# Performance work log

Hardware: AMD Instinct MI355X
Metric: run time of the kernel (lower is better)

Reference implementation:

```python
"""One streaming inference step of a 4-layer hybrid encoder trunk (Hawk RG-LRU layers, then YOCO-style chunk-band attention layers that share one K/V), run for two request groups with the same weights.

Per-layer pattern (DEPTH=4): [RG-LRU + SwiGLU] x2, then the shared K/V is projected once from RMSNorm of the residual stream,
then [chunk-band attention with relative-position bias + SwiGLU] x2. Every sub-layer is pre-RMSNorm with adaLN shift/scale/gate
from a per-sequence conditioning vector c. One final RMSNorm.

Inputs:
  x_prompt (BATCH, SEQ, D_MODEL)       first SEQ frames of BATCH new streams (positions 0..SEQ-1)
  x_sample (DEC_BATCH, DEC_SEQ, D_MODEL) next frames of DEC_BATCH running streams (positions PAST_LEN..)
  c_prompt (BATCH, D_MODEL), c_sample (DEC_BATCH, D_MODEL) conditioning vectors
  state_conv (N_A_LAYERS, DEC_BATCH, CONV_W-1, D_RNN) last 3 conv-input rows of each RG-LRU layer
  state_rnn  (N_A_LAYERS, DEC_BATCH, D_RNN)            RG-LRU hidden state of each RG-LRU layer
  cache_k, cache_v (DEC_BATCH, min(LEFT, PAST_LEN), N_HEADS, HEAD_DIM) newest shared K/V rows (band buffer)
  followed by the weights.
Output tuple:
  (y_prompt (BATCH, SEQ, D_MODEL),
   y_sample (DEC_BATCH, DEC_SEQ, D_MODEL),
   conv_prompt (N_A_LAYERS, BATCH, CONV_W-1, D_RNN), rnn_prompt (N_A_LAYERS, BATCH, D_RNN),
   k_prompt, v_prompt (BATCH, min(LEFT, SEQ), N_HEADS, HEAD_DIM)    band rows the prompt leaves,
   conv_sample (N_A_LAYERS, DEC_BATCH, CONV_W-1, D_RNN), rnn_sample (N_A_LAYERS, DEC_BATCH, D_RNN),
   k_sample, v_sample (DEC_BATCH, DEC_SEQ, N_HEADS, HEAD_DIM)      new K/V rows of the sample frames)
"""
import jax, jax.numpy as jnp
from jax import lax

D_MODEL = 2048
BATCH = 16
SEQ = 2048
DEPTH = 4
DEC_BATCH = 32
DEC_SEQ = 64
PAST_LEN = 2048

CHUNK = 64
N_A_LAYERS = DEPTH // 2
N_B_LAYERS = DEPTH - N_A_LAYERS
D_RNN = D_MODEL
RG_BLOCKS = 8
RG_BLOCK_W = D_RNN // RG_BLOCKS
CONV_W = 4
RG_C = 8.0
N_HEADS = 16
HEAD_DIM = D_MODEL // N_HEADS
LEFT_CHUNKS = 8
LEFT = LEFT_CHUNKS * CHUNK
BAND = LEFT + CHUNK
REL_CLIP = 128
D_FF = ((8 * D_MODEL // 3 + 255) // 256) * 256
EPS = 1e-6


def _rms_norm(x, g):
    xf = x.astype(jnp.float32)
    y = xf * lax.rsqrt(jnp.mean(xf * xf, axis=-1, keepdims=True) + EPS)
    return (y * g.astype(jnp.float32)).astype(x.dtype)


def _modulate(x, shift, scale):
    return x * (1 + scale[:, None, :]) + shift[:, None, :]


def _causal_conv(x, prev, w, b):
    if prev is None:
        prev = jnp.zeros((x.shape[0], CONV_W - 1, x.shape[2]), x.dtype)
    xp = jnp.concatenate([prev.astype(x.dtype), x], axis=1)
    S = x.shape[1]
    y = b + xp[:, 0:S] * w[0]
    for k in range(1, CONV_W):
        y = y + xp[:, k:k + S] * w[k]
    return y, xp[:, -(CONV_W - 1):]


def _lru_combine(left, right):
    a1, b1 = left
    a2, b2 = right
    return a1 * a2, a2 * b1 + b2


def _rg_lru(x, h0, w_a, b_a, w_i, b_i, lam, pos0):
    B, S, C = x.shape
    xb = x.reshape(B, S, RG_BLOCKS, RG_BLOCK_W)
    r = jax.nn.sigmoid(jnp.einsum('bsni,nij->bsnj', xb, w_a).reshape(B, S, C) + b_a)
    i = jax.nn.sigmoid(jnp.einsum('bsni,nij->bsnj', xb, w_i).reshape(B, S, C) + b_i)
    log_a = -RG_C * r.astype(jnp.float32) * jax.nn.softplus(-lam.astype(jnp.float32))
    a = jnp.exp(log_a)
    mult = jnp.sqrt(-jnp.expm1(2.0 * log_a))
    pos = pos0 + jnp.arange(S)
    mult = jnp.where((pos == 0)[None, :, None], 1.0, mult)
    u = mult * (i * x).astype(jnp.float32)
    a_cum, h = lax.associative_scan(_lru_combine, (a, u), axis=1)
    if h0 is not None:
        h = h + a_cum * h0.astype(jnp.float32)[:, None, :]
    return h.astype(x.dtype), h[:, -1]


def _recurrent_block(xn, conv_prev, h0, p, a, pos0):
    gate = jax.nn.gelu(xn @ p['rg_w_gate'][a])
    xb = xn @ p['rg_w_in'][a]
    xc, conv_new = _causal_conv(xb, conv_prev, p['rg_conv_w'][a], p['rg_conv_b'][a])
    h, h_last = _rg_lru(xc, h0, p['rg_w_a'][a], p['rg_b_a'][a], p['rg_w_i'][a], p['rg_b_i'][a],
                        p['rg_lambda'][a], pos0)
    return (h * gate) @ p['rg_w_out'][a], conv_new, h_last


def _band_attention(q, k_new, v_new, k_past, v_past, rel_table):
    B, S, H, Dh = q.shape
    n_chunks = -(-S // CHUNK)
    s_pad = n_chunks * CHUNK
    if k_past is not None:
        k_past = k_past[:, -LEFT:]
        v_past = v_past[:, -LEFT:]
    n_past = 0 if k_past is None else k_past.shape[1]

    def assemble(new, past):
        parts = [jnp.zeros((B, LEFT - n_past, H, Dh), new.dtype)]
        if past is not None:
            parts.append(past.astype(new.dtype))
        parts += [new, jnp.zeros((B, s_pad - S, H, Dh), new.dtype)]
        return jnp.concatenate(parts, axis=1)

    k_full = assemble(k_new, k_past)
    v_full = assemble(v_new, v_past)
    rows = jnp.arange(LEFT + s_pad)
    valid = (rows >= LEFT - n_past) & (rows < LEFT + S)
    q_blocks = jnp.pad(q, ((0, 0), (0, s_pad - S), (0, 0), (0, 0)))
    q_blocks = q_blocks.reshape(B, n_chunks, CHUNK, H, Dh).transpose(1, 0, 2, 3, 4)
    qi = jnp.arange(CHUNK)[:, None]
    kj = jnp.arange(BAND)[None, :]
    rel_idx = jnp.clip(LEFT + qi - kj, -REL_CLIP, REL_CLIP) + REL_CLIP
    bias = rel_table[rel_idx].astype(jnp.float32).transpose(2, 0, 1)
    scale = HEAD_DIM ** -0.5

    def one_chunk(args):
        qb, c = args
        start = c * CHUNK
        kb = lax.dynamic_slice_in_dim(k_full, start, BAND, axis=1)
        vb = lax.dynamic_slice_in_dim(v_full, start, BAND, axis=1)
        vmask = lax.dynamic_slice_in_dim(valid, start, BAND, axis=0)
        s = jnp.einsum('bqhd,bkhd->bhqk', qb, kb).astype(jnp.float32) * scale + bias
        s = jnp.where(vmask, s, -1e30)
        pr = jax.nn.softmax(s, axis=-1).astype(vb.dtype)
        return jnp.einsum('bhqk,bkhd->bqhd', pr, vb)

    out = lax.map(one_chunk, (q_blocks, jnp.arange(n_chunks)))
    return out.transpose(1, 0, 2, 3, 4).reshape(B, s_pad, H, Dh)[:, :S]


def _trunk(x, c, pos0, conv_state, rnn_state, k_cache, v_cache, p):
    B, S, _ = x.shape
    cs = jax.nn.silu(c)
    conv_out, rnn_out = [], []
    k_new = None
    v_new = None
    for layer in range(DEPTH):
        mod = cs @ p['ada_w'][layer] + p['ada_b'][layer]
        sh1, sc1, g1, sh2, sc2, g2 = jnp.split(mod, 6, axis=-1)
        if layer == N_A_LAYERS:
            kvn = _rms_norm(x, p['g_kv'])
            k_new = (kvn @ p['w_k']).reshape(B, S, N_HEADS, HEAD_DIM)
            v_new = (kvn @ p['w_v']).reshape(B, S, N_HEADS, HEAD_DIM)
        hn = _modulate(_rms_norm(x, p['g_mix'][layer]), sh1, sc1)
        if layer < N_A_LAYERS:
            cp = None if conv_state is None else conv_state[layer]
            h0 = None if rnn_state is None else rnn_state[layer]
            out, cst, hst = _recurrent_block(hn, cp, h0, p, layer, pos0)
            conv_out.append(cst)
            rnn_out.append(hst)
        else:
            bl = layer - N_A_LAYERS
            q = (hn @ p['w_q'][bl]).reshape(B, S, N_HEADS, HEAD_DIM)
            o = _band_attention(q, k_new, v_new, k_cache, v_cache, p['rel_bias'][bl])
            out = o.reshape(B, S, N_HEADS * HEAD_DIM) @ p['w_o'][bl]
        x = x + g1[:, None, :] * out
        hf = _modulate(_rms_norm(x, p['g_ffn'][layer]), sh2, sc2)
        ff = (jax.nn.silu(hf @ p['ffn_w1'][layer]) * (hf @ p['ffn_w3'][layer])) @ p['ffn_w2'][layer]
        x = x + g2[:, None, :] * ff
    y = _rms_norm(x, p['g_final'])
    return y, jnp.stack(conv_out), jnp.stack(rnn_out), k_new, v_new


def setup_inputs(seed: int = 0) -> dict:
    key = jax.random.key(seed)
    ks = iter(jax.random.split(key, 40))
    f32 = jnp.float32

    def nrm(shape, scale):
        return jax.random.normal(next(ks), shape, f32) * scale

    D = D_MODEL
    HHD = N_HEADS * HEAD_DIM
    l_cache = min(LEFT, PAST_LEN)
    u = jax.random.uniform(next(ks), (N_A_LAYERS, D_RNN), f32, 0.9, 0.999)
    a0 = u ** (1.0 / RG_C)
    rg_lambda = jnp.log(a0) - jnp.log1p(-a0)
    return {
        'x_prompt': nrm((BATCH, SEQ, D), 1.0),
        'x_sample': nrm((DEC_BATCH, DEC_SEQ, D), 1.0),
        'c_prompt': nrm((BATCH, D), 1.0),
        'c_sample': nrm((DEC_BATCH, D), 1.0),
        'state_conv': nrm((N_A_LAYERS, DEC_BATCH, CONV_W - 1, D_RNN), 1.0),
        'state_rnn': nrm((N_A_LAYERS, DEC_BATCH, D_RNN), 0.5),
        'cache_k': nrm((DEC_BATCH, l_cache, N_HEADS, HEAD_DIM), 1.0),
        'cache_v': nrm((DEC_BATCH, l_cache, N_HEADS, HEAD_DIM), 1.0),
        'ada_w': nrm((DEPTH, D, 6 * D), D ** -0.5),
        'ada_b': nrm((DEPTH, 6 * D), 0.02),
        'g_mix': 1.0 + nrm((DEPTH, D), 0.02),
        'g_ffn': 1.0 + nrm((DEPTH, D), 0.02),
        'rg_w_in': nrm((N_A_LAYERS, D, D_RNN), D ** -0.5),
        'rg_w_gate': nrm((N_A_LAYERS, D, D_RNN), D ** -0.5),
        'rg_conv_w': nrm((N_A_LAYERS, CONV_W, D_RNN), CONV_W ** -0.5),
        'rg_conv_b': nrm((N_A_LAYERS, D_RNN), 0.02),
        'rg_w_a': nrm((N_A_LAYERS, RG_BLOCKS, RG_BLOCK_W, RG_BLOCK_W), RG_BLOCK_W ** -0.5),
        'rg_b_a': nrm((N_A_LAYERS, D_RNN), 0.02),
        'rg_w_i': nrm((N_A_LAYERS, RG_BLOCKS, RG_BLOCK_W, RG_BLOCK_W), RG_BLOCK_W ** -0.5),
        'rg_b_i': nrm((N_A_LAYERS, D_RNN), 0.02),
        'rg_lambda': rg_lambda,
        'rg_w_out': nrm((N_A_LAYERS, D_RNN, D), D_RNN ** -0.5),
        'g_kv': 1.0 + nrm((D,), 0.02),
        'w_k': nrm((D, HHD), D ** -0.5),
        'w_v': nrm((D, HHD), D ** -0.5),
        'w_q': nrm((N_B_LAYERS, D, HHD), D ** -0.5),
        'w_o': nrm((N_B_LAYERS, HHD, D), HHD ** -0.5),
        'rel_bias': nrm((N_B_LAYERS, 2 * REL_CLIP + 1, N_HEADS), 0.5),
        'ffn_w1': nrm((DEPTH, D, D_FF), D ** -0.5),
        'ffn_w3': nrm((DEPTH, D, D_FF), D ** -0.5),
        'ffn_w2': nrm((DEPTH, D_FF, D), D_FF ** -0.5),
        'g_final': 1.0 + nrm((D,), 0.02),
    }


def reference(x_prompt, x_sample, c_prompt, c_sample, state_conv, state_rnn, cache_k, cache_v,
              ada_w, ada_b, g_mix, g_ffn, rg_w_in, rg_w_gate, rg_conv_w, rg_conv_b, rg_w_a, rg_b_a,
              rg_w_i, rg_b_i, rg_lambda, rg_w_out, g_kv, w_k, w_v, w_q, w_o, rel_bias,
              ffn_w1, ffn_w3, ffn_w2, g_final):
    p = {
        'ada_w': ada_w, 'ada_b': ada_b, 'g_mix': g_mix, 'g_ffn': g_ffn,
        'rg_w_in': rg_w_in, 'rg_w_gate': rg_w_gate, 'rg_conv_w': rg_conv_w, 'rg_conv_b': rg_conv_b,
        'rg_w_a': rg_w_a, 'rg_b_a': rg_b_a, 'rg_w_i': rg_w_i, 'rg_b_i': rg_b_i,
        'rg_lambda': rg_lambda, 'rg_w_out': rg_w_out, 'g_kv': g_kv, 'w_k': w_k, 'w_v': w_v,
        'w_q': w_q, 'w_o': w_o, 'rel_bias': rel_bias,
        'ffn_w1': ffn_w1, 'ffn_w3': ffn_w3, 'ffn_w2': ffn_w2, 'g_final': g_final,
    }
    y_prompt, conv_prompt, rnn_prompt, k_p, v_p = _trunk(x_prompt, c_prompt, 0, None, None, None, None, p)
    keep = min(LEFT, x_prompt.shape[1])
    k_prompt = k_p[:, -keep:]
    v_prompt = v_p[:, -keep:]
    y_sample, conv_sample, rnn_sample, k_sample, v_sample = _trunk(
        x_sample, c_sample, PAST_LEN, state_conv, state_rnn, cache_k, cache_v, p)
    return (y_prompt, y_sample, conv_prompt, rnn_prompt, k_prompt, v_prompt,
            conv_sample, rnn_sample, k_sample, v_sample)
```

## Files before the change

kernel.hip:

```cpp
#include <hip/hip_runtime.h>
#include <cstdio>
#include <cstdint>

typedef unsigned short bf16_t;
typedef short bf16x8 __attribute__((ext_vector_type(8)));
typedef float f32x4 __attribute__((ext_vector_type(4)));
typedef float f32x2 __attribute__((ext_vector_type(2)));
typedef unsigned u32x2 __attribute__((ext_vector_type(2)));
typedef unsigned u32x4 __attribute__((ext_vector_type(4)));
#define LAS __attribute__((address_space(3)))

constexpr int D = 2048, DFF = 5632, NH = 16, HD = 128;
constexpr int PB = 16, PS = 2048, SB = 32, SS = 64;
constexpr int TP = PB * PS;
constexpr int TS = SB * SS;
constexpr int T = TP + TS;
constexpr int NBB = PB + SB;
constexpr int MODW = 6 * D;
constexpr int LEFT = 512, BAND = 576, RELC = 128;
constexpr float EPS = 1e-6f;

constexpr size_t O_Y = 0;
constexpr int XPITCH = 2 * 2048;
constexpr size_t O_CONVP = (size_t)T * D;
constexpr size_t O_RNNP = O_CONVP + 2 * PB * 3 * D;
constexpr size_t O_KP = O_RNNP + 2 * PB * D;
constexpr size_t O_VP = O_KP + (size_t)PB * LEFT * D;
constexpr size_t O_CONVS = O_VP + (size_t)PB * LEFT * D;
constexpr size_t O_RNNS = O_CONVS + 2 * SB * 3 * D;
constexpr size_t O_KS = O_RNNS + 2 * SB * D;
constexpr size_t O_VS = O_KS + (size_t)SB * SS * D;
constexpr size_t O_END = O_VS + (size_t)SB * SS * D;
static_assert(O_END == 114032640, "output size");

constexpr size_t MiB = 1u << 20;
constexpr size_t WS_CTL = 0, CTL_ZERO_BYTES = 1 * MiB;
constexpr size_t WS_MOD = 1 * MiB;
constexpr size_t WS_WGI = 10 * MiB;
constexpr size_t WS_WRGO = 42 * MiB;
constexpr size_t WS_WAI = 58 * MiB;
constexpr size_t WS_WKV = 62 * MiB;
constexpr size_t WS_WQ = 78 * MiB;
constexpr size_t WS_WO = 94 * MiB;
constexpr size_t WS_W13 = 110 * MiB;
constexpr size_t WS_W2 = 286 * MiB;
constexpr size_t WS_HN = 374 * MiB;
constexpr size_t WS_BA = 510 * MiB;
constexpr size_t WS_BB = 646 * MiB;
constexpr size_t WS_BC = 782 * MiB;
constexpr size_t WS_HID = 918 * MiB;
constexpr size_t WS_KS = 1292 * MiB;
constexpr size_t WS_VS = 1364 * MiB;
constexpr size_t WS_SSQ = 1454 * MiB;
constexpr size_t SSQ_BYTES = 9 * (size_t)34816 * 8;
constexpr size_t WS_GM = 1438 * MiB;
constexpr size_t WS_SHW = 1442 * MiB;
constexpr size_t SHW_GI = 0, SHW_Q = 2 * 48 * 4096, SHW_13 = SHW_Q + 2 * 48 * 2048;
constexpr size_t WS_END = 1458 * MiB;
constexpr int EPI_LDS_OFF = 139264 + 2048, EPI_LDS_HALF = 6144;
constexpr int CW_BAR = 4096;

__device__ __forceinline__ float bf2f(bf16_t b) { return __uint_as_float(((unsigned)b) << 16); }
__device__ __forceinline__ unsigned f2bf(float f) { unsigned u = __float_as_uint(f); return (u + 0x7fffu + ((u >> 16) & 1u)) >> 16; }
__device__ __forceinline__ unsigned pk2(float lo, float hi) { return f2bf(lo) | (f2bf(hi) << 16); }
__device__ __forceinline__ int row_bb(int m) { return m < TP ? (m >> 11) : PB + ((m - TP) >> 6); }
__device__ __forceinline__ float fast_sigmoid(float x) { return __builtin_amdgcn_rcpf(1.0f + __expf(-x)); }
__device__ __forceinline__ f32x4 sigmoid4(const f32x4& x) { const f32x4 t = x * (-1.4426950408889634f); f32x4 e; e[0] = __builtin_amdgcn_exp2f(t[0]); e[1] = __builtin_amdgcn_exp2f(t[1]); e[2] = __builtin_amdgcn_exp2f(t[2]); e[3] = __builtin_amdgcn_exp2f(t[3]);
    const f32x4 d = e + 1.0f; f32x4 s; s[0] = __builtin_amdgcn_rcpf(d[0]); s[1] = __builtin_amdgcn_rcpf(d[1]); s[2] = __builtin_amdgcn_rcpf(d[2]); s[3] = __builtin_amdgcn_rcpf(d[3]); return s; }
__device__ __forceinline__ f32x4 gelu_tanh4(const f32x4& x) { const f32x4 u = (x * x * 0.044715f + 1.0f) * x * 1.5957691216057308f; return x * sigmoid4(u); }
__device__ __forceinline__ float gelu_tanh_fast(float x) { const float u = 1.5957691216057308f * (x + 0.044715f * x * x * x); return x * __builtin_amdgcn_rcpf(1.0f + __expf(-u)); }
#define LDS_WAIT() asm volatile("s_waitcnt lgkmcnt(0)" ::: "memory")
#define VM_WAIT() asm volatile("s_waitcnt vmcnt(0)" ::: "memory")

namespace pg8 {
#define PG8_LAS __attribute__((address_space(3)))
typedef unsigned short bf16_t;
typedef short bf16x8 __attribute__((ext_vector_type(8)));
typedef float f32x4 __attribute__((ext_vector_type(4)));
typedef unsigned u32x4 __attribute__((ext_vector_type(4)));
constexpr int BM = 256, BK = 64, HALF = 128, HTB = HALF * BK * 2  , STAGE_BYTES = 8 * HTB, NXCD = 8, WGM = 8;

__host__ __device__ __forceinline__ int lds_byte(int r, int c) { const int st = (r >> 4) * 2 + (c >> 5), rr = r & 15, cc = c & 31, ob = rr * 64 + cc * 2; return st * 1024 + (ob ^ (((ob >> 9) & 1) << 5)); }
__host__ __device__ __forceinline__ void stage_rc(int b, int& R, int& C) { const int st = b / 1024, sb = b % 1024, swz = sb ^ (((sb >> 9) & 1) << 5); R = (st >> 1) * 16 + swz / 64; C = (st & 1) * 32 + (swz % 64) / 2; }
__host__ __device__ __forceinline__ int perm32(int rho) { const int n = rho >> 4, i = rho & 15; return 8 * (i >> 2) + 4 * n + (i & 3); }

struct Unit { int pm, pn; };
struct Gemm { const bf16_t* A; const bf16_t* Bt; int M, N, K; };

template <int WG  > struct StaticOrderT {
    int nM, nN, nwg, G, c;
    __host__ __device__ void init(int M, int N, int G_, int c_) { nM = M / BM; nN = N / BM; nwg = nM * nN; G = G_; c = c_; }
    __host__ __device__ bool next(int i, Unit& u) const {
        const long L = (long)i * G + c; if (L >= nwg) return false;
        int wgid = (int)L; { const int q = nwg / NXCD, r = nwg % NXCD, xcd = wgid % NXCD, off = wgid / NXCD; wgid = (xcd < r ? xcd * (q + 1) : r * (q + 1) + (xcd - r) * q) + off; }
        const int nig = WG * nN, gid = wgid / nig, fm = gid * WG, gsz = (nM - fm) < WG ? (nM - fm) : WG;
        u.pm = fm + ((wgid % nig) % gsz); u.pn = (wgid % nig) / gsz; return true;
    }
    __device__ __forceinline__ void a_ready(const Unit&) const {}
    __device__ __forceinline__ void done(const Unit&) const {}
};
typedef StaticOrderT<WGM> StaticOrder;
#ifndef WG_GI
#define WG_GI 4
#endif
#ifndef WG_KV
#define WG_KV 4
#endif
#ifndef WG_Q
#define WG_Q 4
#endif
#ifndef WG_F13
#define WG_F13 4
#endif
#ifndef WG_R
#define WG_R 4
#endif
#ifndef WG_F2
#define WG_F2 4
#endif
typedef StaticOrderT<WG_GI> ORD_GI; typedef StaticOrderT<WG_KV> ORD_KV; typedef StaticOrderT<WG_Q> ORD_Q; typedef StaticOrderT<WG_F13> ORD_F13; typedef StaticOrderT<WG_R> ORD_R; typedef StaticOrderT<WG_F2> ORD_F2;
__device__ __forceinline__ unsigned cvt_pk_bf16(float lo, float hi) { unsigned r; asm volatile("v_cvt_pk_bf16_f32 %0, %1, %2" : "=v"(r) : "v"(lo), "v"(hi)); return r; }
typedef unsigned long long ssq_t;
constexpr float SSQ_SCALE = 65536.0f;
__device__ __forceinline__ ssq_t ssq_fix(float s) { return (ssq_t)(s * SSQ_SCALE + 0.5f); }
__device__ __forceinline__ float rstd_of(ssq_t ssq) { return __builtin_amdgcn_rsqf((float)ssq * (1.0f / (SSQ_SCALE * D)) + EPS); }
__device__ __forceinline__ void dma1k(const void* gsrc_lane, PG8_LAS unsigned char* dst_wave) { __builtin_amdgcn_global_load_lds((const unsigned*)gsrc_lane, (PG8_LAS unsigned*)dst_wave, 16, 0, 0); }
__device__ __forceinline__ void prefetch_norm(PG8_LAS unsigned char* area, const ssq_t* ssq, const float* shw, int shw_pitch, int pm, int pn, int wid, int lane) {
    if (wid < 2) dma1k(ssq + (size_t)pm * BM + wid * 128 + 2 * lane, area + wid * 1024);
    else if (wid < 6 && shw) { const int k = wid - 2, bb = row_bb(pm * BM + (k >> 1) * HALF + (k & 1) * 64); dma1k(shw + (size_t)bb * shw_pitch + pn * BM + 4 * lane, area + 2048 + k * 1024); }
}
__device__ __forceinline__ ssq_t lds_ssq(PG8_LAS unsigned char* area, int lrow) { return *(const PG8_LAS ssq_t*)(area + lrow * 8); }
__device__ __forceinline__ f32x4 lds_shw(PG8_LAS unsigned char* area, int k, int lcol) { return *(const PG8_LAS f32x4*)(area + 2048 + k * 1024 + lcol * 4); }
__device__ __forceinline__ u32x4 pack8(const f32x4& v0, const f32x4& v1) { u32x4 w; w.x = cvt_pk_bf16(v0[0], v0[1]); w.y = cvt_pk_bf16(v0[2], v0[3]); w.z = cvt_pk_bf16(v1[0], v1[1]); w.w = cvt_pk_bf16(v1[2], v1[3]); return w; }
__device__ __forceinline__ float sq4(const f32x4& o) { return (o[0] * o[0] + o[1] * o[1]) + (o[2] * o[2] + o[3] * o[3]); }

__device__ __forceinline__ void unpack8(const u32x4& w, f32x4& lo, f32x4& hi) {
    lo[0] = __uint_as_float(w.x << 16); lo[1] = __uint_as_float(w.x & 0xffff0000u); lo[2] = __uint_as_float(w.y << 16); lo[3] = __uint_as_float(w.y & 0xffff0000u);
    hi[0] = __uint_as_float(w.z << 16); hi[1] = __uint_as_float(w.z & 0xffff0000u); hi[2] = __uint_as_float(w.w << 16); hi[3] = __uint_as_float(w.w & 0xffff0000u); }
__device__ __forceinline__ void resid_body(const f32x4 (&acc)[2][2][4][2], int row0  , int col0  , int fq,
                                           bf16_t* __restrict__ x, const float* __restrict__ gvec, bf16_t* __restrict__ xg, const float* __restrict__ gm, bf16_t* __restrict__ xkv, const float* __restrict__ gkv, ssq_t* __restrict__ ssq) {
#pragma unroll
    for (int ai = 0; ai < 2; ++ai) { const int bb = row_bb(row0 + ai * HALF);
        f32x4 g[2][2], q[2][2]; u32x4 xw[4][2];
#pragma unroll
        for (int bj = 0; bj < 2; ++bj)
#pragma unroll
            for (int n = 0; n < 2; ++n) { g[bj][n] = *(const f32x4*)(gvec + (size_t)bb * MODW + col0 + bj * HALF + 4 * n); q[bj][n] = xg ? *(const f32x4*)(gm + (size_t)bb * D + col0 + bj * HALF + 4 * n) : (f32x4){0.f, 0.f, 0.f, 0.f}; }
#pragma unroll
        for (int m = 0; m < 4; ++m)
#pragma unroll
            for (int bj = 0; bj < 2; ++bj) xw[m][bj] = *(const u32x4*)(x + (size_t)(row0 + ai * HALF + m * 16) * XPITCH + col0 + bj * HALF);
        asm volatile("s_waitcnt vmcnt(0)" ::: "memory");
#pragma unroll
        for (int m = 0; m < 4; ++m) { const int row = row0 + ai * HALF + m * 16; float s = 0.f;
#pragma unroll
            for (int bj = 0; bj < 2; ++bj) { f32x4 o0, o1; unpack8(xw[m][bj], o0, o1); o0 = o0 + g[bj][0] * acc[ai][bj][m][0]; o1 = o1 + g[bj][1] * acc[ai][bj][m][1];
                const u32x4 pw = pack8(o0, o1); *(u32x4*)(x + (size_t)row * XPITCH + col0 + bj * HALF) = pw;
                unpack8(pw, o0, o1);
                s += sq4(o0) + sq4(o1);
                if (xg) *(u32x4*)(xg + (size_t)row * D + col0 + bj * HALF) = pack8(o0 * q[bj][0], o1 * q[bj][1]);
                if (xkv) *(u32x4*)(xkv + (size_t)row * D + col0 + bj * HALF) = pack8(o0 * *(const f32x4*)(gkv + col0 + bj * HALF), o1 * *(const f32x4*)(gkv + col0 + bj * HALF + 4)); }
            s += __int_as_float(__builtin_amdgcn_ds_swizzle(__float_as_int(s), 0x401f));
            { auto r2 = __builtin_amdgcn_permlane32_swap(__float_as_uint(s), __float_as_uint(s), false, false); s = __uint_as_float(r2[0]) + __uint_as_float(r2[1]); }
            if (fq == 0) __hip_atomic_fetch_add(ssq + row, ssq_fix(s), __ATOMIC_RELAXED, __HIP_MEMORY_SCOPE_AGENT); }
    }
}
struct EpiResidP {
    static constexpr bool PERM = true, AFTER_DRAIN = false;
    bf16_t* x; const float* gvec;
    bf16_t* xg; const float* gm;
    bf16_t* xkv; const float* gkv;
    ssq_t* ssq;
    __device__ __forceinline__ void prefetch(PG8_LAS unsigned char*, const Unit&, int, int) const {}
    __device__ __forceinline__ void operator()(const f32x4 (&acc)[2][2][4][2], const Unit& u, int wr, int wc, int fr, int fq, PG8_LAS unsigned char*) const {
        resid_body(acc, u.pm * BM + wr * 64 + fr, u.pn * BM + wc * 32 + 8 * fq, fq, x, gvec, xg, gm, xkv, gkv, ssq);
    }
};
__device__ __forceinline__ void gatein_body(const f32x4 (&acc)[2][2][4][2], int row0, int n0  , bool isx, bf16_t* __restrict__ gate, bf16_t* __restrict__ xb, float* __restrict__ convp, float* __restrict__ convs,
                                            PG8_LAS unsigned char* area, int lrow0  , int lcol0  , int wr) {
    const int col0 = n0 - (isx ? D : 0);
    ssq_t rs[2][4]; f32x4 sh[2][2][2];
#pragma unroll
    for (int ai = 0; ai < 2; ++ai) {
#pragma unroll
        for (int m = 0; m < 4; ++m) rs[ai][m] = lds_ssq(area, lrow0 + ai * HALF + m * 16);
#pragma unroll
        for (int bj = 0; bj < 2; ++bj)
#pragma unroll
            for (int n = 0; n < 2; ++n) sh[ai][bj][n] = lds_shw(area, ai * 2 + wr, lcol0 + bj * HALF + 4 * n); }
#pragma unroll
    for (int ai = 0; ai < 2; ++ai)
#pragma unroll
        for (int m = 0; m < 4; ++m) { const int row = row0 + ai * HALF + m * 16; const float r = rstd_of(rs[ai][m]);
            float* cdst = nullptr;
            if (isx) { if (row < TP) { const int b = row >> 11, t = row & (PS - 1); if (t >= PS - 3) cdst = convp + ((size_t)b * 3 + (t - (PS - 3))) * D; }
                       else { const int mm = row - TP, b = mm >> 6, t = mm & (SS - 1); if (t >= SS - 3) cdst = convs + ((size_t)b * 3 + (t - (SS - 3))) * D; } }
#pragma unroll
            for (int bj = 0; bj < 2; ++bj) { f32x4 v0 = acc[ai][bj][m][0] * r + sh[ai][bj][0], v1 = acc[ai][bj][m][1] * r + sh[ai][bj][1]; const int c = col0 + bj * HALF;
                if (!isx) {
                    v0 = gelu_tanh4(v0); v1 = gelu_tanh4(v1);
                    *(u32x4*)(gate + (size_t)row * D + c) = pack8(v0, v1);
                } else {
                    *(u32x4*)(xb + (size_t)row * D + c) = pack8(v0, v1);
                    if (cdst) { *(f32x4*)(cdst + c) = v0; *(f32x4*)(cdst + c + 4) = v1; }
                } } }
}
struct EpiGateInP {
    static constexpr bool PERM = true, AFTER_DRAIN = false;
    bf16_t* gate; bf16_t* xb; float* convp; float* convs; const ssq_t* ssq; const float* shw;
    __device__ __forceinline__ void prefetch(PG8_LAS unsigned char* area, const Unit& u, int wid, int lane) const { prefetch_norm(area, ssq, shw, 2 * D, u.pm, u.pn, wid, lane); }
    __device__ __forceinline__ void operator()(const f32x4 (&acc)[2][2][4][2], const Unit& u, int wr, int wc, int fr, int fq, PG8_LAS unsigned char* area) const {
        gatein_body(acc, u.pm * BM + wr * 64 + fr, u.pn * BM + wc * 32 + 8 * fq, u.pn >= 8, gate, xb, convp, convs, area, wr * 64 + fr, wc * 32 + 8 * fq, wr);
    }
};
__device__ __forceinline__ void ffn13_body(const f32x4 (&acc)[2][2][4][2], int row0, int hcol0, bf16_t* __restrict__ hid, PG8_LAS unsigned char* area, int lrow0, int lcol0, int wr) {
    ssq_t rs[2][4]; f32x4 sh[2][2][2];
#pragma unroll
    for (int ai = 0; ai < 2; ++ai) {
#pragma unroll
        for (int m = 0; m < 4; ++m) rs[ai][m] = lds_ssq(area, lrow0 + ai * HALF + m * 16);
#pragma unroll
        for (int bj = 0; bj < 2; ++bj)
#pragma unroll
            for (int n = 0; n < 2; ++n) sh[ai][bj][n] = lds_shw(area, ai * 2 + wr, lcol0 + bj * HALF + 4 * n); }
#pragma unroll
    for (int ai = 0; ai < 2; ++ai)
#pragma unroll
        for (int m = 0; m < 4; ++m) { const int row = row0 + ai * HALF + m * 16; const float r = rstd_of(rs[ai][m]);
            const f32x4 a0 = acc[ai][0][m][0] * r + sh[ai][0][0], a1 = acc[ai][0][m][1] * r + sh[ai][0][1], b0 = acc[ai][1][m][0] * r + sh[ai][1][0], b1 = acc[ai][1][m][1] * r + sh[ai][1][1];
            const f32x4 h0 = a0 * sigmoid4(a0) * b0, h1 = a1 * sigmoid4(a1) * b1;
            *(u32x4*)(hid + (size_t)row * DFF + hcol0) = pack8(h0, h1); }
}
struct EpiFfn13P {
    static constexpr bool PERM = true, AFTER_DRAIN = false;
    bf16_t* hid; const ssq_t* ssq; const float* shw;
    __device__ __forceinline__ void prefetch(PG8_LAS unsigned char* area, const Unit& u, int wid, int lane) const { prefetch_norm(area, ssq, shw, 2 * DFF, u.pm, u.pn, wid, lane); }
    __device__ __forceinline__ void operator()(const f32x4 (&acc)[2][2][4][2], const Unit& u, int wr, int wc, int fr, int fq, PG8_LAS unsigned char* area) const {
        ffn13_body(acc, u.pm * BM + wr * 64 + fr, u.pn * HALF + wc * 32 + 8 * fq, hid, area, wr * 64 + fr, wc * 32 + 8 * fq, wr);
    }
};
__device__ __forceinline__ void kv_body(const f32x4 (&acc)[2][2][4][2], int row0, int col0, bool isv, bf16_t* __restrict__ kvp  , bf16_t* __restrict__ kvs  , float* __restrict__ out, PG8_LAS unsigned char* area, int lrow0) {
    ssq_t rs[2][4];
#pragma unroll
    for (int ai = 0; ai < 2; ++ai)
#pragma unroll
        for (int m = 0; m < 4; ++m) rs[ai][m] = lds_ssq(area, lrow0 + ai * HALF + m * 16);
#pragma unroll
    for (int ai = 0; ai < 2; ++ai)
#pragma unroll
        for (int m = 0; m < 4; ++m) { const int row = row0 + ai * HALF + m * 16; const float r = rstd_of(rs[ai][m]);
            float* fdst = nullptr; bf16_t* dst;
            if (row < TP) { const int b = row >> 11, t = row & (PS - 1); dst = kvp + (size_t)row * D; if (t >= PS - LEFT) fdst = out + (isv ? O_VP : O_KP) + ((size_t)b * LEFT + (t - (PS - LEFT))) * D; }
            else { const int mm = row - TP, b = mm >> 6, t = mm & (SS - 1); dst = kvs + ((size_t)b * BAND + LEFT + t) * D; fdst = out + (isv ? O_VS : O_KS) + (size_t)mm * D; }
#pragma unroll
            for (int bj = 0; bj < 2; ++bj) { const f32x4 v0 = acc[ai][bj][m][0] * r, v1 = acc[ai][bj][m][1] * r; const int c = col0 + bj * HALF;
                *(u32x4*)(dst + c) = pack8(v0, v1);
                if (fdst) { *(f32x4*)(fdst + c) = v0; *(f32x4*)(fdst + c + 4) = v1; } } }
}
struct EpiKVP {
    static constexpr bool PERM = true, AFTER_DRAIN = false;
    bf16_t* kb; bf16_t* vb; bf16_t* ks; bf16_t* vs; float* out; const ssq_t* ssq;
    __device__ __forceinline__ void prefetch(PG8_LAS unsigned char* area, const Unit& u, int wid, int lane) const { prefetch_norm(area, ssq, nullptr, 0, u.pm, u.pn, wid, lane); }
    __device__ __forceinline__ void operator()(const f32x4 (&acc)[2][2][4][2], const Unit& u, int wr, int wc, int fr, int fq, PG8_LAS unsigned char* area) const {
        const bool isv = u.pn >= 8;
        kv_body(acc, u.pm * BM + wr * 64 + fr, (isv ? u.pn - 8 : u.pn) * BM + wc * 32 + 8 * fq, isv, isv ? vb : kb, isv ? vs : ks, out, area, wr * 64 + fr);
    }
};
__device__ __forceinline__ void q_body(const f32x4 (&acc)[2][2][4][2], int row0, int col0, bf16_t* __restrict__ q, PG8_LAS unsigned char* area, int lrow0, int lcol0, int wr) {
    ssq_t rs[2][4]; f32x4 sh[2][2][2];
#pragma unroll
    for (int ai = 0; ai < 2; ++ai) {
#pragma unroll
        for (int m = 0; m < 4; ++m) rs[ai][m] = lds_ssq(area, lrow0 + ai * HALF + m * 16);
#pragma unroll
        for (int bj = 0; bj < 2; ++bj)
#pragma unroll
            for (int n = 0; n < 2; ++n) sh[ai][bj][n] = lds_shw(area, ai * 2 + wr, lcol0 + bj * HALF + 4 * n); }
#pragma unroll
    for (int ai = 0; ai < 2; ++ai)
#pragma unroll
        for (int m = 0; m < 4; ++m) { const int row = row0 + ai * HALF + m * 16; const float r = rstd_of(rs[ai][m]);
#pragma unroll
            for (int bj = 0; bj < 2; ++bj) *(u32x4*)(q + (size_t)row * D + col0 + bj * HALF) = pack8(acc[ai][bj][m][0] * r + sh[ai][bj][0], acc[ai][bj][m][1] * r + sh[ai][bj][1]); }
}
struct EpiQP {
    static constexpr bool PERM = true, AFTER_DRAIN = false;
    bf16_t* q; const ssq_t* ssq; const float* shw;
    __device__ __forceinline__ void prefetch(PG8_LAS unsigned char* area, const Unit& u, int wid, int lane) const { prefetch_norm(area, ssq, shw, D, u.pm, u.pn, wid, lane); }
    __device__ __forceinline__ void operator()(const f32x4 (&acc)[2][2][4][2], const Unit& u, int wr, int wc, int fr, int fq, PG8_LAS unsigned char* area) const {
        q_body(acc, u.pm * BM + wr * 64 + fr, u.pn * BM + wc * 32 + 8 * fq, q, area, wr * 64 + fr, wc * 32 + 8 * fq, wr);
    }
};

template <class Epi, class Sched, bool ALIGN_EPI = false, bool SP2 = false, int AUXA = 0, int AUXB = 0  >
__device__ __forceinline__ void gemm_phase(PG8_LAS unsigned char* lds, const Gemm g, const Sched& S, const Epi& E, int tid_in) {
    int tid_ = tid_in; asm volatile("" : "+v"(tid_));
    const int tid = tid_, wid = __builtin_amdgcn_readfirstlane(tid >> 6), lane = tid & 63, wr = wid >> 2, wc = wid & 3, fr = lane & 15, fq = lane >> 4;
    const int K = g.K, nt = K / BK;
    unsigned voffA[2], voffB[2];
#pragma unroll
    for (int i = 0; i < 2; ++i) { int R, C; stage_rc(tid * 16 + i * 8192, R, C); const int Rb = Epi::PERM ? ((R & ~31) + perm32(R & 31)) : R;
        voffA[i] = (unsigned)(R * K + C) * 2u; voffB[i] = (unsigned)(Rb * K + C) * 2u; }
    const size_t kstep = (size_t)(BK * 2);
    const size_t hstep = (size_t)HALF * K * 2;
    const size_t tstep = 2 * hstep;
    const unsigned ldsw = (unsigned)wid * 1024u;
    const int aoff = lds_byte(wr * 64 + fr, fq * 8), boff = lds_byte(wc * 32 + fr, fq * 8);
#define PG8_SA(b, h) (((b) * 2 + (h)) * HTB)
#define PG8_SB(b, h) ((4 + (b) * 2 + (h)) * HTB)
    constexpr int AUX_voffA = AUXA, AUX_voffB = AUXB;
#define PG8_STAGE(bufoff, gbase, voff) do { _Pragma("unroll") for (int _i = 0; _i < 2; ++_i) \
        __builtin_amdgcn_global_load_lds((const unsigned*)((const char*)(gbase) + (voff)[_i]), (PG8_LAS unsigned*)(lds + (bufoff) + ldsw + _i * 8192), 16, 0, AUX_##voff); } while (0)
#define PG8_LDA(dst, b, h) do { _Pragma("unroll") for (int m = 0; m < 4; ++m) _Pragma("unroll") for (int k = 0; k < 2; ++k) dst[m][k] = *(const PG8_LAS bf16x8*)(lds + PG8_SA(b, h) + aoff + m * 2048 + k * 1024); } while (0)
#define PG8_LDB(dst, b, h) do { _Pragma("unroll") for (int n = 0; n < 2; ++n) _Pragma("unroll") for (int k = 0; k < 2; ++k) dst[n][k] = *(const PG8_LAS bf16x8*)(lds + PG8_SB(b, h) + boff + n * 2048 + k * 1024); } while (0)
#define PG8_MMA(ai, bj, At, Bt) do { __builtin_amdgcn_s_setprio(1); _Pragma("unroll") for (int m = 0; m < 4; ++m) _Pragma("unroll") for (int n = 0; n < 2; ++n) _Pragma("unroll") for (int k = 0; k < 2; ++k) \
        acc[ai][bj][m][n] = __builtin_amdgcn_mfma_f32_16x16x32_bf16(Bt[n][k], At[m][k], acc[ai][bj][m][n], 0, 0, 0); __builtin_amdgcn_s_setprio(0); } while (0)
#define PG8_WAIT_V(n) asm volatile("s_waitcnt vmcnt(" #n ")" ::: "memory")
#define PG8_WAIT_L(n) asm volatile("s_waitcnt lgkmcnt(" #n ")" ::: "memory")
#define PG8_BAR __builtin_amdgcn_s_barrier()
#define PG8_SCHED __builtin_amdgcn_sched_barrier(0)
    Unit cur, nxt; int ui = 0;
    if (!S.next(0, cur)) return;
    f32x4 acc[2][2][4][2];
#pragma unroll
    for (int a = 0; a < 2; ++a)
#pragma unroll
        for (int b = 0; b < 2; ++b)
#pragma unroll
            for (int m = 0; m < 4; ++m)
#pragma unroll
                for (int n = 0; n < 2; ++n) acc[a][b][m][n] = (f32x4){0.f, 0.f, 0.f, 0.f};
    bf16x8 At[4][2], B0[2][2], B1[2][2];
    const char* cA = (const char*)g.A + (size_t)cur.pm * tstep; const char* cB = (const char*)g.Bt + (size_t)cur.pn * tstep;
    S.a_ready(cur);
    if constexpr (SP2) {
        PG8_STAGE(PG8_SB(0, 0), cB, voffB); PG8_STAGE(PG8_SB(0, 1), cB + hstep, voffB); PG8_STAGE(PG8_SA(0, 0), cA, voffA); PG8_STAGE(PG8_SA(0, 1), cA + hstep, voffA);
        if (wr == 1) PG8_BAR;
        PG8_WAIT_V(2); PG8_BAR;
        PG8_STAGE(PG8_SB(1, 0), cB + kstep, voffB); PG8_STAGE(PG8_SA(1, 0), cA + kstep, voffA); PG8_STAGE(PG8_SB(1, 1), cB + hstep + kstep, voffB);
        PG8_WAIT_V(6); PG8_BAR;
    } else {
        PG8_STAGE(PG8_SB(0, 0), cB, voffB); PG8_STAGE(PG8_SA(0, 0), cA, voffA); PG8_STAGE(PG8_SB(0, 1), cB + hstep, voffB); PG8_STAGE(PG8_SA(0, 1), cA + hstep, voffA);
        if (wr == 1) PG8_BAR;
        PG8_WAIT_V(4); PG8_BAR;
        PG8_STAGE(PG8_SB(1, 0), cB + kstep, voffB); PG8_STAGE(PG8_SA(1, 0), cA + kstep, voffA); PG8_STAGE(PG8_SB(1, 1), cB + hstep + kstep, voffB);
        PG8_WAIT_V(6); PG8_BAR;
    }
    for (;;) {
        const bool has_next = S.next(ui + 1, nxt);
        const char* nA = has_next ? (const char*)g.A + (size_t)nxt.pm * tstep : cA; const char* nB = has_next ? (const char*)g.Bt + (size_t)nxt.pn * tstep : cB;
        PG8_LAS unsigned char* epi_lds = lds + EPI_LDS_OFF + (ui & 1) * EPI_LDS_HALF;
        E.prefetch(epi_lds, cur, wid, lane);
        for (int t = 0; t < nt; t += 2) {
            const bool last = (t == nt - 2);
            const char* a1 = cA + (size_t)(t + 1) * kstep;
            const char* a2 = last ? nA : cA + (size_t)(t + 2) * kstep; const char* b2 = last ? nB : cB + (size_t)(t + 2) * kstep;
            const char* a3 = a2 + kstep; const char* b3 = b2 + kstep;
            if (last && has_next) S.a_ready(nxt);
            if constexpr (SP2) {
            PG8_LDB(B0, 0, 0); PG8_LDB(B1, 0, 1); PG8_SCHED; PG8_LDA(At, 0, 0); PG8_STAGE(PG8_SA(1, 1), a1 + hstep, voffA);
            PG8_WAIT_V(8); PG8_WAIT_L(0); PG8_BAR; PG8_MMA(0, 0, At, B0); PG8_MMA(0, 1, At, B1); PG8_BAR; PG8_SCHED;
            PG8_LDA(At, 0, 1); PG8_STAGE(PG8_SB(0, 0), b2, voffB); PG8_STAGE(PG8_SB(0, 1), b2 + hstep, voffB); PG8_STAGE(PG8_SA(0, 0), a2, voffA);
            PG8_WAIT_V(8); PG8_WAIT_L(0); PG8_BAR; PG8_MMA(1, 0, At, B0); PG8_MMA(1, 1, At, B1); PG8_BAR; PG8_SCHED;
            PG8_LDB(B0, 1, 0); PG8_LDB(B1, 1, 1); PG8_SCHED; PG8_LDA(At, 1, 0); PG8_STAGE(PG8_SA(0, 1), a2 + hstep, voffA);
            PG8_WAIT_V(8); PG8_WAIT_L(0); PG8_BAR; PG8_MMA(0, 0, At, B0); PG8_MMA(0, 1, At, B1); PG8_BAR; PG8_SCHED;
            PG8_LDA(At, 1, 1); PG8_STAGE(PG8_SB(1, 0), b3, voffB); PG8_STAGE(PG8_SB(1, 1), b3 + hstep, voffB); PG8_STAGE(PG8_SA(1, 0), a3, voffA);
            PG8_WAIT_V(8); PG8_WAIT_L(0); PG8_BAR; PG8_MMA(1, 0, At, B0); PG8_MMA(1, 1, At, B1); PG8_BAR; PG8_SCHED;
            } else {
            PG8_LDB(B0, 0, 0); PG8_SCHED; PG8_LDA(At, 0, 0); PG8_STAGE(PG8_SA(1, 1), a1 + hstep, voffA);
            PG8_WAIT_L(8); PG8_BAR; PG8_WAIT_L(0); PG8_MMA(0, 0, At, B0); PG8_BAR; PG8_SCHED;
            PG8_LDB(B1, 0, 1); PG8_STAGE(PG8_SB(0, 0), b2, voffB);
            PG8_BAR; PG8_WAIT_L(0); PG8_MMA(0, 1, At, B1); PG8_BAR;
            PG8_LDA(At, 0, 1); PG8_STAGE(PG8_SA(0, 0), a2, voffA);
            PG8_BAR; PG8_WAIT_L(0); PG8_MMA(1, 0, At, B0); PG8_BAR; PG8_SCHED;
            PG8_STAGE(PG8_SB(0, 1), b2 + hstep, voffB);
            PG8_WAIT_V(6); PG8_BAR; PG8_MMA(1, 1, At, B1); PG8_BAR;
            PG8_LDB(B0, 1, 0); PG8_SCHED; PG8_LDA(At, 1, 0); PG8_STAGE(PG8_SA(0, 1), a2 + hstep, voffA);
            PG8_WAIT_L(8); PG8_BAR; PG8_WAIT_L(0); PG8_MMA(0, 0, At, B0); PG8_BAR; PG8_SCHED;
            PG8_LDB(B1, 1, 1); PG8_STAGE(PG8_SB(1, 0), b3, voffB);
            PG8_BAR; PG8_WAIT_L(0); PG8_MMA(0, 1, At, B1); PG8_BAR;
            PG8_LDA(At, 1, 1); PG8_STAGE(PG8_SA(1, 0), a3, voffA);
            PG8_BAR; PG8_WAIT_L(0); PG8_MMA(1, 0, At, B0); PG8_BAR; PG8_SCHED;
            PG8_STAGE(PG8_SB(1, 1), b3 + hstep, voffB);
            PG8_WAIT_V(6); PG8_BAR; PG8_MMA(1, 1, At, B1); PG8_BAR;
            }
        }
        if constexpr (ALIGN_EPI) { if (wr == 0) PG8_BAR; }
        if constexpr (!Epi::AFTER_DRAIN) { E(acc, cur, wr, wc, fr, fq, epi_lds); S.done(cur); }
        if (!has_next) break;
#pragma unroll
        for (int a = 0; a < 2; ++a)
#pragma unroll
            for (int b = 0; b < 2; ++b)
#pragma unroll
                for (int m = 0; m < 4; ++m)
#pragma unroll
                    for (int n = 0; n < 2; ++n) acc[a][b][m][n] = (f32x4){0.f, 0.f, 0.f, 0.f};
        cur = nxt; cA = nA; cB = nB; ++ui;
        if constexpr (ALIGN_EPI) { if (wr == 1) PG8_BAR; }
    }
    PG8_WAIT_V(0);
    if constexpr (!ALIGN_EPI) { if (wr == 0) PG8_BAR; }
    PG8_BAR;
    if constexpr (Epi::AFTER_DRAIN) { E.fused(acc, cur, wr, wc, fr, fq, lds, wid, lane); S.done(cur); }
#undef PG8_SA
#undef PG8_SB
#undef PG8_STAGE
#undef PG8_LDA
#undef PG8_LDB
#undef PG8_MMA
#undef PG8_WAIT_V
#undef PG8_WAIT_L
#undef PG8_BAR
#undef PG8_SCHED
}
}
#undef LAS
#define LAS __attribute__((address_space(3)))
#define XB_TMO      128
#define XB_XCNT(j)  (256  + 64 * (j))
#define XB_XSUB(j)  (1280 + 64 * (j))
#define XB_XGEN(j)  (2304 + 64 * (j))
#define XB_TOP      3328
#define XB_TOPGEN   3392
#define XCD_BAR_WORDS 3456
#define XB_SPIN_CAP (1u << 22)

__device__ __forceinline__ unsigned xb_ld(unsigned* p)              { return __hip_atomic_load(p, __ATOMIC_RELAXED, __HIP_MEMORY_SCOPE_AGENT); }
__device__ __forceinline__ unsigned xb_add(unsigned* p, unsigned v) { return __hip_atomic_fetch_add(p, v, __ATOMIC_RELAXED, __HIP_MEMORY_SCOPE_AGENT); }
__device__ __forceinline__ unsigned xb_xcc_id() { return (unsigned)__builtin_amdgcn_s_getreg((3 << 11) | 20) & 0xFu; }
#define XB_SPIN(cond, bar) do { unsigned _sp = 0; while (cond) { __builtin_amdgcn_s_sleep(1); \
    if ((++_sp & 255u) == 0u) { if (xb_ld(&(bar)[XB_TMO])) break; if (_sp > XB_SPIN_CAP) { atomicAdd(&(bar)[XB_TMO], 1u); break; } } } } while (0)

struct XcdBarrier {
    unsigned* bar; unsigned x;
    volatile LAS unsigned* st;
};

__device__ __forceinline__ XcdBarrier xcd_barrier_post(unsigned* bar, volatile LAS unsigned* st) {
    XcdBarrier b; b.bar = bar; b.x = xb_xcc_id(); b.st = st;
    if (threadIdx.x == 0) (void)xb_add(&bar[XB_XCNT(b.x)], 1u);
    return b;
}
__device__ __forceinline__ void xcd_barrier_complete(unsigned* bar, unsigned x, unsigned& nloc, unsigned& nx) {
    const unsigned G = gridDim.x * gridDim.y * gridDim.z;
    unsigned sum, cnt, mine, sp = 0u;
    for (;;) {
        sum = 0u; cnt = 0u; mine = 0u;
#pragma unroll
        for (unsigned j = 0; j < 16; ++j) { const unsigned c = xb_ld(&bar[XB_XCNT(j)]); sum += c; cnt += (c > 0u) ? 1u : 0u; mine = (j == x) ? c : mine; }
        if (sum == G) break;
        __builtin_amdgcn_s_sleep(1);
        if ((++sp & 255u) == 0u) { if (xb_ld(&bar[XB_TMO])) break; if (sp > XB_SPIN_CAP) { atomicAdd(&bar[XB_TMO], 1u); break; } }
    }
    nloc = mine > 0u ? mine : 1u; nx = cnt > 0u ? cnt : 1u;
}

__device__ __forceinline__ void xcd_barrier(const XcdBarrier& b) {
    asm volatile("s_waitcnt vmcnt(0)" ::: "memory");
    __syncthreads();
    if (threadIdx.x == 0) {
        unsigned* bar = b.bar;
        __builtin_amdgcn_s_waitcnt(0);
        unsigned nloc = b.st[0], nx = b.st[1];
        if (nloc == 0u) { xcd_barrier_complete(bar, b.x, nloc, nx); b.st[0] = nloc; b.st[1] = nx; }
        const unsigned old = xb_add(&bar[XB_XSUB(b.x)], 1u);
        const unsigned gen = old / nloc;
        if (old + 1u == (gen + 1u) * nloc) {
            __builtin_amdgcn_fence(__ATOMIC_RELEASE, "agent");
            asm volatile("s_waitcnt vmcnt(0)" ::: "memory");
            const unsigned og = xb_add(&bar[XB_TOP], 1u);
            const unsigned tg = og / nx;
            if (og + 1u == (tg + 1u) * nx) xb_add(&bar[XB_TOPGEN], 1u);
            else XB_SPIN(xb_ld(&bar[XB_TOPGEN]) == tg, bar);
            __builtin_amdgcn_fence(__ATOMIC_ACQUIRE, "agent");
            xb_add(&bar[XB_XGEN(b.x)], 1u);
            asm volatile("s_waitcnt vmcnt(0)" ::: "memory");
        } else {
            XB_SPIN(xb_ld(&bar[XB_XGEN(b.x)]) == gen, bar);
            __builtin_amdgcn_fence(__ATOMIC_ACQUIRE, "agent");
            asm volatile("s_waitcnt vmcnt(0)" ::: "memory");
        }
    }
    __syncthreads();
}
namespace att {
typedef short s16x4 __attribute__((ext_vector_type(4)));
typedef float f32x16 __attribute__((ext_vector_type(16)));
constexpr int SHM_V = 16384, SHM_K = 16384;
constexpr int OFF_V = 0, OFF_K = 2 * SHM_V, OFF_WS = OFF_K + 2 * SHM_K, OFF_TB = OFF_WS + 8 * 64 * 4;
constexpr float SCALE = 0.088388347648318440f, LOG2E = 1.4426950408889634f, CS = SCALE * LOG2E;
constexpr float THR2 = 8.0f * LOG2E;
#define KSWZ(row, colB) ((row) * 256 + ((colB) ^ (((row) & 7) << 4)))
#define SBAR() __builtin_amdgcn_sched_barrier(0)
__device__ __forceinline__ int crow(int r, int hi) { return (r & 3) + 8 * (r >> 2) + 4 * hi; }
__device__ __forceinline__ unsigned cvtpk(float lo, float hi) { unsigned r; asm volatile("v_cvt_pk_bf16_f32 %0, %1, %2" : "=v"(r) : "v"(lo), "v"(hi)); return r; }
__device__ __forceinline__ void qkt(f32x16& p0, f32x16& p1, const char* Ks, const bf16x8* qr, int r32, int hi) {
  p0 = f32x16{}; p1 = f32x16{};
#pragma unroll
  for (int d0 = 0; d0 < 8; ++d0) { const int cb = (d0 * 16 + hi * 8) * 2;
    const bf16x8 b0 = *reinterpret_cast<const bf16x8*>(Ks + KSWZ(r32, cb));
    const bf16x8 b1 = *reinterpret_cast<const bf16x8*>(Ks + KSWZ(32 + r32, cb));
    p0 = __builtin_amdgcn_mfma_f32_32x32x16_bf16(b0, qr[d0], p0, 0, 0, 0);
    p1 = __builtin_amdgcn_mfma_f32_32x32x16_bf16(b1, qr[d0], p1, 0, 0, 0); }
}
__device__ __forceinline__ int v_st(int k, int c) { const int kk = (k & ~0xC) | ((k & 4) << 1) | ((k & 8) >> 1); return ((kk >> 3) * 4 + (c >> 5)) * 512 + ((kk & 7) * 32 + (c & 31)) * 2; }
__device__ __forceinline__ int v_rd_base(int lane) { return ((lane & 3) << 3) | (((lane >> 2) & 3) << 6) | (((lane >> 4) & 1) << 5) | (((lane >> 5) & 1) << 8); }
constexpr int v_rd_off(int d0, int ks, int half) { return d0 * 512 + ks * 4096 + half * 2048; }
template <int OFF> __device__ __forceinline__ s16x4 tr_read(int vb) { s16x4 r; asm volatile("ds_read_b64_tr_b16 %0, %1 offset:%2" : "=&v"(r) : "v"(vb), "i"(OFF) : "memory"); return r; }
template <int D0> __device__ __forceinline__ void pv_one(f32x16& od, int vb, bf16x8 pa0, bf16x8 pa1, bf16x8 pa2, bf16x8 pa3) {
  const s16x4 l0 = tr_read<v_rd_off(D0, 0, 0)>(vb), h0 = tr_read<v_rd_off(D0, 0, 1)>(vb), l1 = tr_read<v_rd_off(D0, 1, 0)>(vb), h1 = tr_read<v_rd_off(D0, 1, 1)>(vb);
  const s16x4 l2 = tr_read<v_rd_off(D0, 2, 0)>(vb), h2 = tr_read<v_rd_off(D0, 2, 1)>(vb), l3 = tr_read<v_rd_off(D0, 3, 0)>(vb), h3 = tr_read<v_rd_off(D0, 3, 1)>(vb);
  asm volatile("s_waitcnt lgkmcnt(0)" ::: "memory"); SBAR();
#define PK(L, H) (bf16x8){L[0], L[1], L[2], L[3], H[0], H[1], H[2], H[3]}
  od = __builtin_amdgcn_mfma_f32_32x32x16_bf16(pa0, PK(l0, h0), od, 0, 0, 0);
  od = __builtin_amdgcn_mfma_f32_32x32x16_bf16(pa1, PK(l1, h1), od, 0, 0, 0);
  od = __builtin_amdgcn_mfma_f32_32x32x16_bf16(pa2, PK(l2, h2), od, 0, 0, 0);
  od = __builtin_amdgcn_mfma_f32_32x32x16_bf16(pa3, PK(l3, h3), od, 0, 0, 0);
#undef PK
}
__device__ __forceinline__ void band_unit(const bf16_t* __restrict__ Qb, bf16_t* __restrict__ Ob, const bf16_t* __restrict__ Kh, const bf16_t* __restrict__ Vh, const float* __restrict__ relb, int h, int c0, int nw, char* lds, int tid_in) {
  int tid = tid_in; asm volatile("" : "+v"(tid));
  const int wid = __builtin_amdgcn_readfirstlane(tid >> 6), lane = tid & 63, r32 = lane & 31, hi = lane >> 5;
  char* V_lds = lds + OFF_V; char* K_lds = lds + OFF_K;
  float* wsf = (float*)(lds + OFF_WS) + wid * 64; float* li_l = wsf; float* al_l = wsf + 32; float* tb = (float*)(lds + OFF_TB);
  const bool won = wid < nw; const int cw = c0 + (wid >> 1);
  const int t_lo = c0 > 8 ? c0 - 8 : 0, t_hi = c0 + ((nw + 1) >> 1) - 1;
  if (tid < 257) tb[tid] = relb[tid * NH + h] * LOG2E;
  float m_reg = -1e30f, l_reg = 0.f; f32x16 o[4] = {}; bf16x8 qr[8];
  { const bf16_t* Qw = Qb + (size_t)((won ? wid : 0) * 32 + r32) * D + hi * 8;
#pragma unroll
    for (int d0 = 0; d0 < 8; ++d0) qr[d0] = *reinterpret_cast<const bf16x8*>(Qw + d0 * 16); }
  const int sr = tid >> 4, sc = (tid & 15) * 8, vst0 = v_st(sr, sc), vst1 = v_st(32 + sr, sc);
  const int vb0 = (int)(uintptr_t)V_lds + v_rd_base(lane);
  bf16x8 vs0, vs1, ks0, ks1;
#define SLOAD(k0) do { vs0 = *reinterpret_cast<const bf16x8*>(&Vh[(size_t)((k0) + sr) * D + sc]); vs1 = *reinterpret_cast<const bf16x8*>(&Vh[(size_t)((k0) + 32 + sr) * D + sc]); \
    ks0 = *reinterpret_cast<const bf16x8*>(&Kh[(size_t)((k0) + sr) * D + sc]); ks1 = *reinterpret_cast<const bf16x8*>(&Kh[(size_t)((k0) + 32 + sr) * D + sc]); } while (0)
#define SWRITE(b) do { *(bf16x8*)(V_lds + (b) * SHM_V + vst0) = vs0; *(bf16x8*)(V_lds + (b) * SHM_V + vst1) = vs1; const int kc = sc * 2; \
    *(bf16x8*)(K_lds + (b) * SHM_K + KSWZ(sr, kc)) = ks0; *(bf16x8*)(K_lds + (b) * SHM_K + KSWZ(32 + sr, kc)) = ks1; } while (0)
  SLOAD(t_lo * 64); asm volatile("s_waitcnt vmcnt(0)" ::: "memory"); SWRITE(0); __syncthreads();
  for (int t = t_lo; t <= t_hi; ++t) {
    const int buf = (t - t_lo) & 1;
    if (t < t_hi) SLOAD((t + 1) * 64);
    const int dch = cw - t;
    if (won && dch >= 0 && dch <= 8) {
      f32x16 p0, p1;
      qkt(p0, p1, K_lds + buf * SHM_K, qr, r32, hi);
      if (dch >= 3) { const float bc = tb[256];
#pragma unroll
        for (int r = 0; r < 16; ++r) { p0[r] = fmaf(p0[r], CS, bc); p1[r] = fmaf(p1[r], CS, bc); } }
      else { const int base = 64 * dch + 32 * (wid & 1) + r32 - 4 * hi;
#pragma unroll
        for (int r = 0; r < 16; ++r) { const int j0 = (r & 3) + 8 * (r >> 2); int i0 = base - j0, i1 = base - 32 - j0; i0 = (i0 > 128 ? 128 : i0) + 128; i1 = (i1 > 128 ? 128 : i1) + 128;
          p0[r] = fmaf(p0[r], CS, tb[i0]); p1[r] = fmaf(p1[r], CS, tb[i1]); } }
      float pmax = p0[0];
#pragma unroll
      for (int r = 1; r < 16; ++r) pmax = fmaxf(pmax, p0[r]);
#pragma unroll
      for (int r = 0; r < 16; ++r) pmax = fmaxf(pmax, p1[r]);
      { auto rr = __builtin_amdgcn_permlane32_swap(__float_as_uint(pmax), __float_as_uint(pmax), false, false); pmax = fmaxf(__uint_as_float(rr[0]), __uint_as_float(rr[1])); }
      float mn, alpha;
      if (__all(pmax - m_reg <= THR2)) { mn = m_reg; alpha = 1.f; } else { mn = fmaxf(m_reg, pmax); alpha = __builtin_amdgcn_exp2f(m_reg - mn); m_reg = mn; }
      float ps = 0.f;
#pragma unroll
      for (int r = 0; r < 16; ++r) { p0[r] = __builtin_amdgcn_exp2f(p0[r] - mn); p1[r] = __builtin_amdgcn_exp2f(p1[r] - mn); ps += p0[r] + p1[r]; }
      { auto rr = __builtin_amdgcn_permlane32_swap(__float_as_uint(ps), __float_as_uint(ps), false, false); ps = __uint_as_float(rr[0]) + __uint_as_float(rr[1]); }
      l_reg = l_reg * alpha + ps;
      if (__any(alpha < 1.f)) { if (hi == 0) al_l[r32] = alpha; asm volatile("s_waitcnt lgkmcnt(0)" ::: "memory");
#pragma unroll
        for (int d = 0; d < 4; ++d)
#pragma unroll
          for (int r = 0; r < 16; ++r) o[d][r] *= al_l[crow(r, hi)]; }
      bf16x8 pa0, pa1, pa2, pa3;
#define PK4(P, BASE, OUT) do { unsigned a0 = cvtpk(P[BASE + 0], P[BASE + 1]), a1 = cvtpk(P[BASE + 2], P[BASE + 3]); unsigned b0 = cvtpk(P[BASE + 4], P[BASE + 5]), b1 = cvtpk(P[BASE + 6], P[BASE + 7]); \
    auto r0 = __builtin_amdgcn_permlane32_swap(a0, b0, false, false); auto r1 = __builtin_amdgcn_permlane32_swap(a1, b1, false, false); u32x4 w = {r0[0], r1[0], r0[1], r1[1]}; OUT = *reinterpret_cast<bf16x8*>(&w); } while (0)
      PK4(p0, 0, pa0); PK4(p0, 8, pa1); PK4(p1, 0, pa2); PK4(p1, 8, pa3);
#undef PK4
      const int vb = vb0 + buf * SHM_V;
      pv_one<0>(o[0], vb, pa0, pa1, pa2, pa3); pv_one<1>(o[1], vb, pa0, pa1, pa2, pa3); pv_one<2>(o[2], vb, pa0, pa1, pa2, pa3); pv_one<3>(o[3], vb, pa0, pa1, pa2, pa3);
    }
    if (t < t_hi) { asm volatile("s_waitcnt vmcnt(0)" ::: "memory"); SWRITE(buf ^ 1); }
    __syncthreads();
  }
  if (hi == 0) li_l[r32] = l_reg; asm volatile("s_waitcnt lgkmcnt(0)" ::: "memory");
  if (won) {
    char* ost = lds + wid * 8192;
#pragma unroll
    for (int r = 0; r < 16; ++r) { const int orow = crow(r, hi); const float rl = __builtin_amdgcn_rcpf(li_l[orow]);
#pragma unroll
      for (int d0 = 0; d0 < 4; ++d0) *(bf16_t*)(ost + orow * 256 + (d0 * 32 + r32) * 2) = (bf16_t)f2bf(o[d0][r] * rl); }
    asm volatile("s_waitcnt lgkmcnt(0)" ::: "memory");
    bf16_t* Ow = Ob + (size_t)(wid * 32) * D;
#pragma unroll
    for (int k = 0; k < 8; ++k) { const int row = (lane >> 4) + 4 * k, c16 = lane & 15; const u32x4 v = *(const u32x4*)(ost + row * 256 + c16 * 16); *(u32x4*)(Ow + (size_t)row * D + c16 * 8) = v; }
  }
  __syncthreads();
#undef SLOAD
#undef SWRITE
}
#undef KSWZ
#undef SBAR

__device__ __forceinline__ void attn_phase(char* lds, const bf16_t* Q, bf16_t* O, const bf16_t* Kp, const bf16_t* Vp, const bf16_t* Ks, const bf16_t* Vs, const float* relb, int vcu, int G, int tid) {
  for (int bh = vcu; bh < PB * NH; bh += G) { const int b = bh >> 4, h = bh & 15;
    const bf16_t* Kh = Kp + (size_t)b * PS * D + h * HD; const bf16_t* Vh = Vp + (size_t)b * PS * D + h * HD;
    for (int qb = 0; qb < 8; ++qb) band_unit(Q + ((size_t)b * PS + qb * 256) * D + h * HD, O + ((size_t)b * PS + qb * 256) * D + h * HD, Kh, Vh, relb, h, 4 * qb, 8, lds, tid); }
  for (int u = vcu; u < SB * NH; u += G) { const int b = u >> 4, h = u & 15;
    band_unit(Q + ((size_t)TP + (size_t)b * SS) * D + h * HD, O + ((size_t)TP + (size_t)b * SS) * D + h * HD, Ks + (size_t)b * BAND * D + h * HD, Vs + (size_t)b * BAND * D + h * HD, relb, h, 8, 2, lds, tid); }
}
}

namespace rg {
constexpr int XP = 264, GP = 136;
constexpr int OFF_XB = 0, OFF_XC = 35840, OFF_GT = 69632, OFF_CW = 87040;
constexpr float LOG2E = 1.4426950408889634f;
__device__ __forceinline__ float softplus_neg(float l) {
    const float y = __expf(-fabsf(l)); const float lp = y < 0.02f ? y * (1.f - y * (0.5f - y * (0.33333334f - 0.25f * y))) : __logf(1.f + y); return (l > 0.f ? 0.f : -l) + lp; }
__device__ __forceinline__ float neg_expm1(float x) {
    const float s = -x * (1.f + x * (0.5f + x * (0.16666667f + x * (0.041666668f + x * (0.0083333338f + x * 0.0013888889f))))); const float e = 1.f - __expf(x); return x > -0.3f ? s : e; }
__device__ __forceinline__ float neg_expm1_series(float x) { return -x * (1.f + x * (0.5f + x * (0.16666667f + x * (0.041666668f + x * (0.0083333338f + x * 0.0013888889f))))); }
__device__ __forceinline__ float bperm(float v, int addr) { return __int_as_float(__builtin_amdgcn_ds_bpermute(addr, __float_as_int(v))); }
__device__ __forceinline__ bf16x8 cvt8(const float* p) { const f32x4 a = *(const f32x4*)p, b = *(const f32x4*)(p + 4); u32x4 w; w.x = pk2(a[0], a[1]); w.y = pk2(a[2], a[3]); w.z = pk2(b[0], b[1]); w.w = pk2(b[2], b[3]); return *reinterpret_cast<bf16x8*>(&w); }

__device__ __forceinline__ void rg_unit(char* lds, const bf16_t* __restrict__ xb, const bf16_t* __restrict__ gin, bf16_t* __restrict__ hgo, const bf16_t* __restrict__ wai, const float* __restrict__ cw, const float* __restrict__ cb,
                                        const float* __restrict__ b_a, const float* __restrict__ b_i, const float* __restrict__ lam, const float* __restrict__ sconv, const float* __restrict__ h0p, float* __restrict__ rnn_out,
                                        size_t m0, int nchunks, int cbase, int hf, bool pos0, int tid_in) {
    int tid = tid_in; asm volatile("" : "+v"(tid));
    const int wid = __builtin_amdgcn_readfirstlane(tid >> 6), lane = tid & 63, fr = lane & 15, fq = lane >> 4;
    bf16_t* XB = (bf16_t*)(lds + OFF_XB); bf16_t* XC = (bf16_t*)(lds + OFF_XC); bf16_t* GT = (bf16_t*)(lds + OFF_GT); float* CW = (float*)(lds + OFF_CW);
    const int chl = hf * 128 + 16 * wid + fr, ch = cbase + chl, gcol = cbase + hf * 128;
    bf16x8 Bf[2][8];
#pragma unroll
    for (int nt = 0; nt < 2; ++nt)
#pragma unroll
        for (int ks = 0; ks < 8; ++ks) Bf[nt][ks] = *reinterpret_cast<const bf16x8*>(wai + (size_t)(2 * chl + nt) * 256 + 32 * ks + 8 * fq);
    if (tid < 256) {
#pragma unroll
        for (int k = 0; k < 4; ++k) CW[k * 256 + tid] = cw[k * D + cbase + tid];
        CW[4 * 256 + tid] = cb[cbase + tid]; }
    const float ba = b_a[ch], bi = b_i[ch], sp = softplus_neg(lam[ch]), c8l = -8.f * sp * LOG2E, c2 = -16.f * sp;
    float H = h0p ? h0p[ch] : 0.f;
    const bool small_x = __all(c2 > -0.3f);
#pragma unroll
    for (int i = 0; i < 5; ++i) { const int p = tid + 512 * i; if (p < 67 * 32) { const int row = p >> 5, pc = p & 31; bf16x8 v;
        if (row >= 3) v = *reinterpret_cast<const bf16x8*>(xb + (m0 + row - 3) * D + cbase + 8 * pc);
        else if (sconv) v = cvt8(sconv + (size_t)row * D + cbase + 8 * pc); else v = (bf16x8){0, 0, 0, 0, 0, 0, 0, 0};
        *reinterpret_cast<bf16x8*>(XB + row * XP + 8 * pc) = v; } }
#pragma unroll
    for (int i = 0; i < 2; ++i) { const int p = tid + 512 * i, row = p >> 4, pc = p & 15; *reinterpret_cast<bf16x8*>(GT + row * GP + 8 * pc) = *reinterpret_cast<const bf16x8*>(gin + (m0 + row) * D + gcol + 8 * pc); }
    __syncthreads();
    const int a16 = (lane >= 16 ? lane - 16 : lane) << 2, a32 = (lane >= 32 ? lane - 32 : lane) << 2, a48 = (fr + 48) << 2;
    for (int c = 0; c < nchunks; ++c) {
        const size_t mc = m0 + (size_t)c * 64; const bool more = c + 1 < nchunks;
        { const int pc = tid & 31, r4 = (tid >> 5) * 4; f32x2 y[4][4], wk[4][4];
          { const f32x4 b0 = *(const f32x4*)(CW + 4 * 256 + 8 * pc), b1 = *(const f32x4*)(CW + 4 * 256 + 8 * pc + 4);
#pragma unroll
            for (int o = 0; o < 4; ++o) { y[o][0] = (f32x2){b0[0], b0[1]}; y[o][1] = (f32x2){b0[2], b0[3]}; y[o][2] = (f32x2){b1[0], b1[1]}; y[o][3] = (f32x2){b1[2], b1[3]}; } }
#pragma unroll
          for (int k = 0; k < 4; ++k) { const f32x4 w0 = *(const f32x4*)(CW + k * 256 + 8 * pc), w1 = *(const f32x4*)(CW + k * 256 + 8 * pc + 4);
              wk[k][0] = (f32x2){w0[0], w0[1]}; wk[k][1] = (f32x2){w0[2], w0[3]}; wk[k][2] = (f32x2){w1[0], w1[1]}; wk[k][3] = (f32x2){w1[2], w1[3]}; }
#pragma unroll
          for (int j = 0; j < 7; ++j) { const u32x4 xr = *reinterpret_cast<const u32x4*>(XB + (r4 + j) * XP + 8 * pc); f32x2 xv[4];
              xv[0] = (f32x2){__uint_as_float(xr.x << 16), __uint_as_float(xr.x & 0xffff0000u)}; xv[1] = (f32x2){__uint_as_float(xr.y << 16), __uint_as_float(xr.y & 0xffff0000u)};
              xv[2] = (f32x2){__uint_as_float(xr.z << 16), __uint_as_float(xr.z & 0xffff0000u)}; xv[3] = (f32x2){__uint_as_float(xr.w << 16), __uint_as_float(xr.w & 0xffff0000u)};
#pragma unroll
              for (int o = 0; o < 4; ++o) { const int k = j - o; if (k >= 0 && k < 4) {
#pragma unroll
                  for (int p = 0; p < 4; ++p) y[o][p] = wk[k][p] * xv[p] + y[o][p]; } } }
#pragma unroll
          for (int o = 0; o < 4; ++o) { u32x4 w; w.x = pk2(y[o][0][0], y[o][0][1]); w.y = pk2(y[o][1][0], y[o][1][1]); w.z = pk2(y[o][2][0], y[o][2][1]); w.w = pk2(y[o][3][0], y[o][3][1]); *(u32x4*)(XC + (r4 + o) * XP + 8 * pc) = w; } }
        __syncthreads();
        bf16x8 px[5], pg[2]; int t2 = tid; asm volatile("" : "+v"(t2));
        if (more) {
#pragma unroll
            for (int i = 0; i < 5; ++i) { const int p = t2 + 512 * i; if (p < 67 * 32) px[i] = *reinterpret_cast<const bf16x8*>(xb + (mc + 61 + (p >> 5)) * D + cbase + 8 * (p & 31)); }
#pragma unroll
            for (int i = 0; i < 2; ++i) { const int p = t2 + 512 * i; pg[i] = *reinterpret_cast<const bf16x8*>(gin + (mc + 64 + (p >> 4)) * D + gcol + 8 * (p & 15)); } }
        f32x4 acc[4][2];
#pragma unroll
        for (int m = 0; m < 4; ++m) { acc[m][0] = (f32x4){0.f, 0.f, 0.f, 0.f}; acc[m][1] = (f32x4){0.f, 0.f, 0.f, 0.f}; }
#pragma unroll
        for (int ks = 0; ks < 8; ++ks) { bf16x8 af[4];
#pragma unroll
            for (int m = 0; m < 4; ++m) af[m] = *reinterpret_cast<const bf16x8*>(XC + (16 * m + fr) * XP + 32 * ks + 8 * fq);
#pragma unroll
            for (int m = 0; m < 4; ++m) { acc[m][0] = __builtin_amdgcn_mfma_f32_16x16x32_bf16(af[m], Bf[0][ks], acc[m][0], 0, 0, 0); acc[m][1] = __builtin_amdgcn_mfma_f32_16x16x32_bf16(af[m], Bf[1][ks], acc[m][1], 0, 0, 0); } }
#pragma unroll
        for (int m = 0; m < 4; ++m)
#pragma unroll
            for (int rgi = 0; rgi < 4; ++rgi) { const int tok = 16 * m + 4 * fq + rgi;
                const float xcv = bf2f(XC[tok * XP + chl]);
                const float r = __builtin_amdgcn_rcpf(1.f + __expf(-(acc[m][0][rgi] + ba))), ig = __builtin_amdgcn_rcpf(1.f + __expf(-(acc[m][1][rgi] + bi)));
                const float av = __builtin_amdgcn_exp2f(r * c8l); const float x2 = r * c2;
                float mult = __builtin_amdgcn_sqrtf(small_x ? neg_expm1_series(x2) : neg_expm1(x2)); if (pos0 && c == 0 && tok == 0) mult = 1.f;
                acc[m][0][rgi] = av; acc[m][1][rgi] = mult * ig * xcv; }
#pragma unroll
        for (int m = 0; m < 4; ++m) {
            float A = 1.f, B = 0.f;
#pragma unroll
            for (int rgi = 0; rgi < 4; ++rgi) { B = acc[m][0][rgi] * B + acc[m][1][rgi]; A *= acc[m][0][rgi]; }
            { const float Ap = bperm(A, a16), Bp = bperm(B, a16); if (fq >= 1) { B = A * Bp + B; A = A * Ap; } }
            { const float Ap = bperm(A, a32), Bp = bperm(B, a32); if (fq >= 2) { B = A * Bp + B; A = A * Ap; } }
            float Ae = bperm(A, a16), Be = bperm(B, a16); if (fq == 0) { Ae = 1.f; Be = 0.f; }
            const float At = bperm(A, a48), Bt = bperm(B, a48);
            float h = Ae * H + Be; H = At * H + Bt;
#pragma unroll
            for (int rgi = 0; rgi < 4; ++rgi) { h = acc[m][0][rgi] * h + acc[m][1][rgi]; acc[m][1][rgi] = h; } }
#pragma unroll
        for (int m = 0; m < 4; ++m)
#pragma unroll
            for (int rgi = 0; rgi < 4; ++rgi) { bf16_t* gp = GT + (16 * m + 4 * fq + rgi) * GP + 16 * wid + fr; *gp = (bf16_t)f2bf(acc[m][1][rgi] * bf2f(*gp)); }
        if (!more && fq == 0) rnn_out[ch] = H;
        __syncthreads();
#pragma unroll
        for (int i = 0; i < 2; ++i) { const int p = tid + 512 * i, row = p >> 4, pc = p & 15; *(u32x4*)(hgo + (mc + row) * D + gcol + 8 * pc) = *(const u32x4*)(GT + row * GP + 8 * pc); }
        __syncthreads();
        if (more) {
#pragma unroll
            for (int i = 0; i < 5; ++i) { const int p = t2 + 512 * i; if (p < 67 * 32) *reinterpret_cast<bf16x8*>(XB + (p >> 5) * XP + 8 * (p & 31)) = px[i]; }
#pragma unroll
            for (int i = 0; i < 2; ++i) { const int p = t2 + 512 * i; *reinterpret_cast<bf16x8*>(GT + (p >> 4) * GP + 8 * (p & 15)) = pg[i]; }
            __syncthreads(); }
    }
    __syncthreads();
}

__device__ __forceinline__ void rglru_phase(char* lds, const bf16_t* xb, const bf16_t* gin, bf16_t* hgo, const bf16_t* wai, const float* cw, const float* cb, const float* b_a, const float* b_i, const float* lam,
                                            const float* sconv, const float* srnn, float* rnnp, float* rnns, int vcu, int G, int tid) {
    for (int uu = vcu; uu < (PB + SB) * 16; uu += G) { const bool samp = uu >= PB * 16; const int u = samp ? uu - PB * 16 : uu; const int b = u >> 4, n = (u >> 1) & 7, hf = u & 1;
        rg_unit(lds, xb, gin, hgo, wai + (size_t)n * 512 * 256, cw, cb, b_a, b_i, lam, samp ? sconv + (size_t)b * 3 * D : nullptr, samp ? srnn + (size_t)b * D : nullptr, (samp ? rnns : rnnp) + (size_t)b * D,
                samp ? (size_t)TP + (size_t)b * SS : (size_t)b * PS, samp ? 1 : PS / 64, n * 256, hf, !samp, tid); }
}
}

constexpr int NWAVES = 8;
constexpr int RING_BYTES = 139264;
constexpr int MISC_OFF = RING_BYTES + 320;
constexpr int LDS_BYTES = 155648;
static_assert(EPI_LDS_OFF >= MISC_OFF + 256 && EPI_LDS_OFF + 2 * EPI_LDS_HALF <= LDS_BYTES, "epilogue prefetch area inside the LDS allocation");
using pg8::bf16_t;

__device__ __forceinline__ float lane_xor_f(float v, int lane4) { return __int_as_float(__builtin_amdgcn_ds_bpermute(lane4, __float_as_int(v))); }
__device__ __forceinline__ float wave_sum(float v, int lane) {
#pragma unroll
    for (int o = 1; o < 64; o <<= 1) v += lane_xor_f(v, (lane ^ o) << 2);
    return v;
}
__device__ __forceinline__ float wave_max(float v, int lane) {
#pragma unroll
    for (int o = 1; o < 64; o <<= 1) v = fmaxf(v, lane_xor_f(v, (lane ^ o) << 2));
    return v;
}

struct Args { const float* in[32]; float* out; unsigned char* ws; };
typedef const __attribute__((address_space(4))) unsigned char* kaptr_t;
__device__ __forceinline__ kaptr_t ka_fresh() { kaptr_t ka = (kaptr_t)__builtin_amdgcn_kernarg_segment_ptr(); asm volatile("" : "+s"(ka)); return ka; }
__device__ __forceinline__ const float* arg_in(kaptr_t ka, int i) { return *(const float* const __attribute__((address_space(4)))*)(ka + 8 * i); }
__device__ __forceinline__ float* arg_out(kaptr_t ka) { return *(float* const __attribute__((address_space(4)))*)(ka + 8 * 32); }
__device__ __forceinline__ unsigned char* arg_ws(kaptr_t ka) { return *(unsigned char* const __attribute__((address_space(4)))*)(ka + 8 * 33); }
#define GAS __attribute__((address_space(1)))
struct TItem { const GAS float* W; GAS bf16_t* WT; int K, N, mode, off, item; };
__device__ __forceinline__ void t_load(const TItem& t, float (&v)[32], int lane) {
    const int nblk = t.N / 32, kb = t.item / nblk, nb = t.item % nblk; const GAS float* p = t.W + (size_t)(64 * kb + (lane >> 5)) * t.N + 32 * nb + (lane & 31);
#pragma unroll
    for (int i = 0; i < 32; ++i) v[i] = p[(size_t)(2 * i) * t.N];
}
__device__ __forceinline__ void t_finish(const TItem& t, const float (&v)[32], LAS float* scr, int lane) {
    const int nblk = t.N / 32, kb = t.item / nblk, nb = t.item % nblk, k0 = 64 * kb, n0 = 32 * nb;
#pragma unroll
    for (int i = 0; i < 32; ++i) scr[(2 * i + (lane >> 5)) * 33 + (lane & 31)] = v[i];
    LDS_WAIT(); asm volatile("" ::: "memory");
    const int c = lane & 7;
#pragma unroll
    for (int j = 0; j < 4; ++j) { const int n = (lane >> 3) + 8 * j; const LAS float* s = scr + (8 * c) * 33 + n;
        u32x4 o; o.x = pk2(s[0 * 33], s[1 * 33]); o.y = pk2(s[2 * 33], s[3 * 33]); o.z = pk2(s[4 * 33], s[5 * 33]); o.w = pk2(s[6 * 33], s[7 * 33]);
        const int nc = n0 + n; const int drow = t.mode == 0 ? t.off + nc : (t.mode == 1 ? ((nc >> 7) * 256 + (nc & 127) + t.off) : (2 * nc + t.off));
        *(GAS u32x4*)(t.WT + (size_t)drow * t.K + k0 + 8 * c) = o; }
}
constexpr int T_IB = 2048;
constexpr int T_I13 = 32 * (DFF / 32);
constexpr int T_I2 = (DFF / 64) * 64;
constexpr int T_S0 = 6 * T_IB, T_S1 = T_S0 + 4 * T_IB, T_S2 = T_S1 + 2 * T_IB, T_S3 = T_S2 + 32 * 32, T_S4 = T_S3 + 8 * T_I13, T_S5 = T_S4 + 4 * T_I2;
__device__ __forceinline__ TItem t_decode(kaptr_t ka, int it) {
    unsigned char* ws = arg_ws(ka); TItem t;
    if (it < T_S0) { const int mi = it / T_IB, l = mi / 3, ty = mi % 3;
        t.W = (const GAS float*)((ty == 0 ? arg_in(ka, 13) : (ty == 1 ? arg_in(ka, 12) : arg_in(ka, 21))) + (size_t)l * D * D); t.WT = (GAS bf16_t*)(ty == 2 ? (bf16_t*)(ws + WS_WRGO) + (size_t)l * D * D : (bf16_t*)(ws + WS_WGI) + (size_t)l * 2 * D * D);
        t.K = D; t.N = D; t.mode = 0; t.off = ty == 1 ? D : 0; t.item = it % T_IB; }
    else if (it < T_S1) { const int q = it - T_S0, mi = q / T_IB, l = mi >> 1, ty = mi & 1;
        t.W = (const GAS float*)((ty == 0 ? arg_in(ka, 25) : arg_in(ka, 26)) + (size_t)l * D * D); t.WT = (GAS bf16_t*)((bf16_t*)(ws + (ty == 0 ? WS_WQ : WS_WO)) + (size_t)l * D * D); t.K = D; t.N = D; t.mode = 0; t.off = 0; t.item = q % T_IB; }
    else if (it < T_S2) { const int q = it - T_S1, ty = q / T_IB;
        t.W = (const GAS float*)(ty == 0 ? arg_in(ka, 23) : arg_in(ka, 24)); t.WT = (GAS bf16_t*)((bf16_t*)(ws + WS_WKV)); t.K = D; t.N = D; t.mode = 0; t.off = ty == 0 ? 0 : D; t.item = q % T_IB; }
    else if (it < T_S3) { const int q = it - T_S2, mi = q / 32, ln = mi >> 1, ty = mi & 1;
        t.W = (const GAS float*)((ty == 0 ? arg_in(ka, 16) : arg_in(ka, 18)) + (size_t)ln * 256 * 256); t.WT = (GAS bf16_t*)((bf16_t*)(ws + WS_WAI) + (size_t)ln * 512 * 256); t.K = 256; t.N = 256; t.mode = 2; t.off = ty; t.item = q % 32; }
    else if (it < T_S4) { const int q = it - T_S3, mi = q / T_I13, l = mi >> 1, ty = mi & 1;
        t.W = (const GAS float*)((ty == 0 ? arg_in(ka, 28) : arg_in(ka, 29)) + (size_t)l * D * DFF); t.WT = (GAS bf16_t*)((bf16_t*)(ws + WS_W13) + (size_t)l * 2 * DFF * D); t.K = D; t.N = DFF; t.mode = 1; t.off = ty * 128; t.item = q % T_I13; }
    else { const int q = it - T_S4, l = q / T_I2;
        t.W = (const GAS float*)(arg_in(ka, 30) + (size_t)l * DFF * D); t.WT = (GAS bf16_t*)((bf16_t*)(ws + WS_W2) + (size_t)l * D * DFF); t.K = DFF; t.N = D; t.mode = 0; t.off = 0; t.item = q % T_I2; }
    return t;
}
__device__ __forceinline__ void p0_weights(kaptr_t ka, LAS unsigned char* lds, int gw, int NGW, int wave, int lane) {
    LAS float* scr0 = (LAS float*)(lds + wave * 16896); LAS float* scr1 = scr0 + 64 * 33;
    for (int it = 2 * gw; it < T_S5; it += 2 * NGW) {
        const TItem t0 = t_decode(ka, it), t1 = t_decode(ka, it + 1);
        float v0[32], v1[32];
        t_load(t0, v0, lane); t_load(t1, v1, lane);
        t_finish(t0, v0, scr0, lane); t_finish(t1, v1, scr1, lane);
        LDS_WAIT(); asm volatile("" ::: "memory");
    }
}

__device__ __forceinline__ void p0_cache(const float* __restrict__ ck, const float* __restrict__ cv, bf16_t* __restrict__ KS, bf16_t* __restrict__ VS, int gw, int NGW, int lane) {
    constexpr int STEPS = SB * LEFT * D / 512;
    for (int it0 = 4 * gw; it0 < 2 * STEPS; it0 += 4 * NGW) {
        f32x4 x0[4], x1[4];
#pragma unroll
        for (int u = 0; u < 4; ++u) { const int it = it0 + u; const bool isv = it >= STEPS; const size_t e = (size_t)(isv ? it - STEPS : it) * 512 + lane * 8; const float* src = (isv ? cv : ck) + e; x0[u] = *(const f32x4*)src; x1[u] = *(const f32x4*)(src + 4); }
#pragma unroll
        for (int u = 0; u < 4; ++u) { const int it = it0 + u; const bool isv = it >= STEPS; const size_t e = (size_t)(isv ? it - STEPS : it) * 512 + lane * 8;
            const size_t bj = e >> 11, col = e & (D - 1), b = bj >> 9, j = bj & (LEFT - 1);
            u32x4 w; w.x = pk2(x0[u][0], x0[u][1]); w.y = pk2(x0[u][2], x0[u][3]); w.z = pk2(x1[u][0], x1[u][1]); w.w = pk2(x1[u][2], x1[u][3]);
            *(u32x4*)((isv ? VS : KS) + (b * BAND + j) * D + col) = w; }
    }
}

__device__ __forceinline__ void p0_mod(const float* __restrict__ c_p, const float* __restrict__ c_s, const float* __restrict__ ada_w, const float* __restrict__ ada_b, float* __restrict__ mod, LAS unsigned char* lds, int vcu, int G, int tid) {
    LAS float* cs = (LAS float*)lds;
    LAS float* red = (LAS float*)lds;
    const int cp = tid & 31, ks = tid >> 5, lane = tid & 63, wv = tid >> 6;
    for (int item = vcu; item < 4 * 192; item += G) {
        const int l = item / 192, j0 = (item % 192) * 64;
        f32x2 acc[NBB];
#pragma unroll
        for (int bb = 0; bb < NBB; ++bb) acc[bb] = (f32x2){0.f, 0.f};
        for (int kc = 0; kc < 8; ++kc) {
            __syncthreads();
#pragma unroll 4
            for (int i = 0; i < 24; ++i) { const int idx = tid + 512 * i, bb = idx >> 8, kk = idx & 255; const float c = bb < PB ? c_p[bb * D + kc * 256 + kk] : c_s[(bb - PB) * D + kc * 256 + kk]; cs[kk * NBB + bb] = c / (1.0f + __expf(-c)); }
            __syncthreads();
            f32x2 w2[16];
            const float* wp = ada_w + ((size_t)l * D + kc * 256 + ks * 16) * MODW + j0 + 2 * cp;
#pragma unroll
            for (int i = 0; i < 16; ++i) w2[i] = *(const f32x2*)(wp + (size_t)i * MODW);
#pragma unroll
            for (int i = 0; i < 16; ++i) { const LAS f32x4* cr = (const LAS f32x4*)(cs + (ks * 16 + i) * NBB);
#pragma unroll
                for (int q = 0; q < 12; ++q) { const f32x4 c4 = cr[q];
#pragma unroll
                    for (int e = 0; e < 4; ++e) acc[4 * q + e] += w2[i] * c4[e]; } }
        }
#pragma unroll
        for (int bb = 0; bb < NBB; ++bb) {
            { auto r = __builtin_amdgcn_permlane32_swap(__float_as_uint(acc[bb][0]), __float_as_uint(acc[bb][0]), false, false); acc[bb][0] = __uint_as_float(r[0]) + __uint_as_float(r[1]); }
            { auto r = __builtin_amdgcn_permlane32_swap(__float_as_uint(acc[bb][1]), __float_as_uint(acc[bb][1]), false, false); acc[bb][1] = __uint_as_float(r[0]) + __uint_as_float(r[1]); } }
        __syncthreads();
        if (lane < 32) {
#pragma unroll
            for (int bb = 0; bb < NBB; ++bb) { red[(wv * 96 + 2 * bb) * 32 + lane] = acc[bb][0]; red[(wv * 96 + 2 * bb + 1) * 32 + lane] = acc[bb][1]; } }
        __syncthreads();
#pragma unroll
        for (int i = 0; i < 6; ++i) { const int o = tid + 512 * i, bb = o >> 6, col = o & 63, v = 2 * bb + (col & 1), c2 = col >> 1; float s = ada_b[l * MODW + j0 + col];
#pragma unroll
            for (int w = 0; w < 8; ++w) s += red[(w * 96 + v) * 32 + c2];
            mod[((size_t)l * NBB + bb) * MODW + j0 + col] = s; }
    }
    __syncthreads();
}

__device__ __forceinline__ void gm_tables(const float* __restrict__ g_mix, const float* __restrict__ g_ffn, const float* __restrict__ mod, float* __restrict__ gm, int gtid, int nthreads) {
    for (int e = gtid; e < 8 * NBB * (D / 4); e += nthreads) { const int k4 = e % (D / 4), b = (e / (D / 4)) % NBB, i = e / ((D / 4) * NBB), l = i >> 1;
        const f32x4 g = *(const f32x4*)((i & 1 ? g_ffn : g_mix) + (size_t)l * D + 4 * k4), sc = *(const f32x4*)(mod + ((size_t)l * NBB + b) * MODW + (i & 1 ? 4 * D : D) + 4 * k4);
        *(f32x4*)(gm + ((size_t)i * NBB + b) * D + 4 * k4) = g * (sc + 1.0f); }
}
__device__ __forceinline__ void norm0_pass(const float* __restrict__ xp_, const float* __restrict__ xs_, bf16_t* __restrict__ X, bf16_t* __restrict__ xg, const float* __restrict__ g, const float* __restrict__ mod0, pg8::ssq_t* __restrict__ ssq0, int gw, int NGW, int lane) {
    for (int m0 = gw; m0 < T; m0 += 2 * NGW) {
        const int m1 = m0 + NGW; const bool two = m1 < T; const int mb = two ? m1 : m0;
        const f32x4* xr0 = (const f32x4*)(m0 < TP ? xp_ + (size_t)m0 * D : xs_ + (size_t)(m0 - TP) * D) + lane;
        const f32x4* xr1 = (const f32x4*)(mb < TP ? xp_ + (size_t)mb * D : xs_ + (size_t)(mb - TP) * D) + lane;
        f32x4 v0[8], v1[8];
#pragma unroll
        for (int j = 0; j < 8; ++j) { v0[j] = xr0[64 * j]; v1[j] = xr1[64 * j]; }
#pragma unroll
        for (int r = 0; r < 2; ++r) { if (r == 1 && !two) break; const int m = r ? m1 : m0; const f32x4* v = r ? v1 : v0; float ss = 0.f;
#pragma unroll
            for (int j = 0; j < 8; ++j) ss += (v[j][0] * v[j][0] + v[j][1] * v[j][1]) + (v[j][2] * v[j][2] + v[j][3] * v[j][3]);
            ss = wave_sum(ss, lane); if (lane == 0) ssq0[m] = pg8::ssq_fix(ss);
            const int bb = row_bb(m); const f32x4* gp = (const f32x4*)g + lane; const f32x4* sc = (const f32x4*)(mod0 + (size_t)bb * MODW + D) + lane;
            u32x2* xc = (u32x2*)(X + (size_t)m * XPITCH) + lane; u32x2* o = (u32x2*)(xg + (size_t)m * D) + lane;
#pragma unroll
            for (int j = 0; j < 8; ++j) { { u32x2 w; w.x = pk2(v[j][0], v[j][1]); w.y = pk2(v[j][2], v[j][3]); xc[64 * j] = w; } const f32x4 z = v[j] * (gp[64 * j] * (sc[64 * j] + 1.0f)); u32x2 w; w.x = pk2(z[0], z[1]); w.y = pk2(z[2], z[3]); o[64 * j] = w; } }
    }
}
__device__ __forceinline__ void shw_tile(const float* __restrict__ sh, const bf16_t* __restrict__ Wt, float* __restrict__ dst, int N, int n0, int lane) {
    const int fr = lane & 15, fq = lane >> 4;
    f32x4 acc[3][4];
#pragma unroll
    for (int m = 0; m < 3; ++m)
#pragma unroll
        for (int j = 0; j < 4; ++j) acc[m][j] = (f32x4){0.f, 0.f, 0.f, 0.f};
    const float* ap = sh + (size_t)fr * MODW + 8 * fq; const bf16_t* bp = Wt + (size_t)(n0 + fr) * D + 8 * fq;
#pragma unroll 4
    for (int k0 = 0; k0 < D; k0 += 32) { bf16x8 af[3], bfr[4];
#pragma unroll
        for (int m = 0; m < 3; ++m) { const f32x4 x0 = *(const f32x4*)(ap + (size_t)(16 * m) * MODW + k0), x1 = *(const f32x4*)(ap + (size_t)(16 * m) * MODW + k0 + 4); u32x4 w; w.x = pk2(x0[0], x0[1]); w.y = pk2(x0[2], x0[3]); w.z = pk2(x1[0], x1[1]); w.w = pk2(x1[2], x1[3]); af[m] = *reinterpret_cast<bf16x8*>(&w); }
#pragma unroll
        for (int j = 0; j < 4; ++j) bfr[j] = *reinterpret_cast<const bf16x8*>(bp + (size_t)(16 * j) * D + k0);
#pragma unroll
        for (int m = 0; m < 3; ++m)
#pragma unroll
            for (int j = 0; j < 4; ++j) acc[m][j] = __builtin_amdgcn_mfma_f32_16x16x32_bf16(af[m], bfr[j], acc[m][j], 0, 0, 0); }
#pragma unroll
    for (int m = 0; m < 3; ++m)
#pragma unroll
        for (int j = 0; j < 4; ++j)
#pragma unroll
            for (int r = 0; r < 4; ++r) dst[(size_t)(16 * m + 4 * fq + r) * N + n0 + 16 * j + fr] = acc[m][j][r];
}
__device__ __forceinline__ void shw_phase(const float* __restrict__ mod, unsigned char* ws, int vcu, int G, int wave, int lane) {
    float* shw = (float*)(ws + WS_SHW);
    for (int t = vcu + G * wave; t < 896; t += G * NWAVES) {
        if (t < 128) { const int l = t >> 6, n0 = (t & 63) * 64; shw_tile(mod + (size_t)l * NBB * MODW, (const bf16_t*)(ws + WS_WGI) + (size_t)l * 2 * D * D, shw + SHW_GI + (size_t)l * NBB * 2 * D, 2 * D, n0, lane); }
        else if (t < 192) { const int bl = (t - 128) >> 5, n0 = ((t - 128) & 31) * 64; shw_tile(mod + (size_t)(2 + bl) * NBB * MODW, (const bf16_t*)(ws + WS_WQ) + (size_t)bl * D * D, shw + SHW_Q + (size_t)bl * NBB * D, D, n0, lane); }
        else { const int q = t - 192, l = q / 176, n0 = (q % 176) * 64; shw_tile(mod + (size_t)l * NBB * MODW + 3 * D, (const bf16_t*)(ws + WS_W13) + (size_t)l * 2 * DFF * D, shw + SHW_13 + (size_t)l * NBB * 2 * DFF, 2 * DFF, n0, lane); }
    }
}
__device__ __forceinline__ void final_pass(float* Y, const float* __restrict__ g, const pg8::ssq_t* __restrict__ ssq, int gw, int NGW, int lane) {
    for (int m0 = gw; m0 < T; m0 += 2 * NGW) {
        const int m1 = m0 + NGW; const bool two = m1 < T; const int mb = two ? m1 : m0;
        const u32x2* x0 = (const u32x2*)((const bf16_t*)(Y + (size_t)m0 * D) + D) + lane; const u32x2* x1 = (const u32x2*)((const bf16_t*)(Y + (size_t)mb * D) + D) + lane; const f32x4* gp = (const f32x4*)g + lane;
        u32x2 v0[8], v1[8];
#pragma unroll
        for (int j = 0; j < 8; ++j) { v0[j] = x0[64 * j]; v1[j] = x1[64 * j]; }
        const float r0 = pg8::rstd_of(ssq[m0]), r1 = pg8::rstd_of(ssq[mb]);
        asm volatile("s_waitcnt vmcnt(0)" ::: "memory");
        f32x4* y0 = (f32x4*)(Y + (size_t)m0 * D) + lane; f32x4* y1 = (f32x4*)(Y + (size_t)mb * D) + lane;
#pragma unroll
        for (int j = 0; j < 8; ++j) { const f32x4 xv = {__uint_as_float(v0[j].x << 16), __uint_as_float(v0[j].x & 0xffff0000u), __uint_as_float(v0[j].y << 16), __uint_as_float(v0[j].y & 0xffff0000u)}; y0[64 * j] = (xv * r0) * gp[64 * j]; }
        if (two) {
#pragma unroll
            for (int j = 0; j < 8; ++j) { const f32x4 xv = {__uint_as_float(v1[j].x << 16), __uint_as_float(v1[j].x & 0xffff0000u), __uint_as_float(v1[j].y << 16), __uint_as_float(v1[j].y & 0xffff0000u)}; y1[64 * j] = (xv * r1) * gp[64 * j]; } }
    }
}

#define fresh_tid() ({ int t_ = (wave_s_ << 6) | (int)__builtin_amdgcn_mbcnt_hi(~0u, __builtin_amdgcn_mbcnt_lo(~0u, 0u)); asm volatile("" : "+v"(t_)); t_; })
__device__ __forceinline__ int fresh_s(int v) { asm volatile("" : "+s"(v)); return v; }
#define WSP(off) ((bf16_t*)(arg_ws(ka) + (off)))

__global__ void __launch_bounds__(NWAVES * 64, 2) mega_fwd(Args a_unused) {
    extern __shared__ __attribute__((aligned(16))) unsigned char lds_raw[];
    LAS unsigned char* lds = (LAS unsigned char*)lds_raw;
    const int G_ = gridDim.x, bx_ = blockIdx.x; const int wave_s_ = __builtin_amdgcn_readfirstlane((int)threadIdx.x >> 6);
#define G (fresh_s(G_))
#define bx (fresh_s(bx_))
#define TID (fresh_tid())
#define LANE (fresh_tid() & 63)
#define WAVE (__builtin_amdgcn_readfirstlane(fresh_tid() >> 6))
#define VCU ((G % 8 == 0) ? (bx % 8) * (G / 8) + bx / 8 : bx)
#define GW (VCU * NWAVES + WAVE)
#define NGW (G * NWAVES)
    for (int u = TID; u < (LDS_BYTES - RING_BYTES) / 4; u += NWAVES * 64) ((LAS unsigned*)(lds + RING_BYTES))[u] = 0u;
    __syncthreads();
    XcdBarrier bar;
    { kaptr_t ka = ka_fresh(); bar = xcd_barrier_post((unsigned*)(arg_ws(ka) + WS_CTL) + CW_BAR, (volatile LAS unsigned*)(lds + MISC_OFF) + 8); }
#define GRID_BAR() do { XcdBarrier b2_ = bar; __attribute__((address_space(1))) unsigned* gb_ = (__attribute__((address_space(1))) unsigned*)bar.bar; asm volatile("" : "+s"(gb_), "+s"(b2_.x)); b2_.bar = (unsigned*)gb_; xcd_barrier(b2_); } while (0)

    { kaptr_t ka = ka_fresh(); pg8::ssq_t* sq = (pg8::ssq_t*)(arg_ws(ka) + WS_SSQ);
      for (int i = VCU * (NWAVES * 64) + TID; i < 9 * T; i += G * NWAVES * 64) sq[i] = 0ull; }
    { kaptr_t ka = ka_fresh(); p0_weights(ka, lds, GW, NGW, WAVE, LANE); }
    { kaptr_t ka = ka_fresh(); p0_cache(arg_in(ka, 6), arg_in(ka, 7), WSP(WS_KS), WSP(WS_VS), GW, NGW, LANE); }
    __syncthreads();
    { kaptr_t ka = ka_fresh(); p0_mod(arg_in(ka, 2), arg_in(ka, 3), arg_in(ka, 8), arg_in(ka, 9), (float*)(arg_ws(ka) + WS_MOD), lds, VCU, G, TID); }
    GRID_BAR();

    { kaptr_t ka = ka_fresh(); const float* mod = (const float*)(arg_ws(ka) + WS_MOD);
      gm_tables(arg_in(ka, 10), arg_in(ka, 11), mod, (float*)(arg_ws(ka) + WS_GM), VCU * (NWAVES * 64) + TID, G * NWAVES * 64); }
    { kaptr_t ka = ka_fresh(); shw_phase((const float*)(arg_ws(ka) + WS_MOD), arg_ws(ka), VCU, G, WAVE, LANE); }
    { kaptr_t ka = ka_fresh();
      norm0_pass(arg_in(ka, 0), arg_in(ka, 1), (bf16_t*)(arg_out(ka) + O_Y) + D, WSP(WS_HN), arg_in(ka, 10), (const float*)(arg_ws(ka) + WS_MOD), (pg8::ssq_t*)(arg_ws(ka) + WS_SSQ), GW, NGW, LANE); }
    GRID_BAR();

#define SSQP(i) ((pg8::ssq_t*)(arg_ws(ka) + WS_SSQ) + (size_t)(i) * T)
#define GMP(i) ((const float*)(arg_ws(ka) + WS_GM) + (size_t)(i) * NBB * D)
#define MODL(l) ((const float*)(arg_ws(ka) + WS_MOD) + (size_t)(l) * NBB * MODW)
#define SHWP(off) ((const float*)(arg_ws(ka) + WS_SHW) + (off))
#pragma unroll 1
    for (int l = 0; l < 4; ++l) {
        if (l < 2) {
            { kaptr_t ka = ka_fresh(); float* out = arg_out(ka);
              pg8::Gemm g{WSP(WS_HN), WSP(WS_WGI) + (size_t)l * 2 * D * D, T, 2 * D, D}; pg8::ORD_GI S; S.init(T, 2 * D, G, bx);
              pg8::EpiGateInP E{WSP(WS_BA), WSP(WS_BB), out + O_CONVP + (size_t)l * PB * 3 * D, out + O_CONVS + (size_t)l * SB * 3 * D, SSQP(2 * l), SHWP(SHW_GI + (size_t)l * NBB * 2 * D)};
              pg8::gemm_phase<pg8::EpiGateInP, pg8::ORD_GI, true, true>(lds, g, S, E, TID); }
            GRID_BAR();
            { kaptr_t ka = ka_fresh(); float* out = arg_out(ka);
              rg::rglru_phase((char*)lds_raw, WSP(WS_BB), WSP(WS_BA), WSP(WS_HN), WSP(WS_WAI) + (size_t)l * 8 * 512 * 256, arg_in(ka, 14) + (size_t)l * 4 * D, arg_in(ka, 15) + (size_t)l * D, arg_in(ka, 17) + (size_t)l * D, arg_in(ka, 19) + (size_t)l * D,
                              arg_in(ka, 20) + (size_t)l * D, arg_in(ka, 4) + (size_t)l * SB * 3 * D, arg_in(ka, 5) + (size_t)l * SB * D, out + O_RNNP + (size_t)l * PB * D, out + O_RNNS + (size_t)l * SB * D, VCU, G, TID); }
            GRID_BAR();
            { kaptr_t ka = ka_fresh();
              pg8::Gemm g{WSP(WS_HN), WSP(WS_WRGO) + (size_t)l * D * D, T, D, D}; pg8::ORD_R S; S.init(T, D, G, bx);
              pg8::EpiResidP E{(bf16_t*)(arg_out(ka) + O_Y) + D, MODL(l) + 2 * D, WSP(WS_BA), GMP(2 * l + 1), nullptr, nullptr, SSQP(2 * l + 1)};
              pg8::gemm_phase<pg8::EpiResidP, pg8::ORD_R, true, true>(lds, g, S, E, TID); }
        } else {
            if (l == 2) { kaptr_t ka = ka_fresh();
              pg8::Gemm g{WSP(WS_BA), WSP(WS_WKV), T, 2 * D, D}; pg8::ORD_KV S; S.init(T, 2 * D, G, bx);
              pg8::EpiKVP E{WSP(WS_BB), WSP(WS_BC), WSP(WS_KS), WSP(WS_VS), arg_out(ka), SSQP(4)};
              pg8::gemm_phase<pg8::EpiKVP, pg8::ORD_KV, true, true>(lds, g, S, E, TID); }
            { kaptr_t ka = ka_fresh();
              pg8::Gemm g{WSP(WS_HN), WSP(WS_WQ) + (size_t)(l - 2) * D * D, T, D, D}; pg8::ORD_Q S; S.init(T, D, G, bx);
              pg8::EpiQP E{WSP(WS_HID), SSQP(2 * l), SHWP(SHW_Q + (size_t)(l - 2) * NBB * D)};
              pg8::gemm_phase<pg8::EpiQP, pg8::ORD_Q, true, true>(lds, g, S, E, TID); }
            GRID_BAR();
            { kaptr_t ka = ka_fresh();
              att::attn_phase((char*)lds_raw, WSP(WS_HID), WSP(WS_HN), WSP(WS_BB), WSP(WS_BC), WSP(WS_KS), WSP(WS_VS), arg_in(ka, 27) + (size_t)(l - 2) * (2 * RELC + 1) * NH, VCU, G, TID); }
            GRID_BAR();
            { kaptr_t ka = ka_fresh();
              pg8::Gemm g{WSP(WS_HN), WSP(WS_WO) + (size_t)(l - 2) * D * D, T, D, D}; pg8::ORD_R S; S.init(T, D, G, bx);
              pg8::EpiResidP E{(bf16_t*)(arg_out(ka) + O_Y) + D, MODL(l) + 2 * D, WSP(WS_BA), GMP(2 * l + 1), nullptr, nullptr, SSQP(2 * l + 1)};
              pg8::gemm_phase<pg8::EpiResidP, pg8::ORD_R, true, true>(lds, g, S, E, TID); }
        }
        GRID_BAR();
        { kaptr_t ka = ka_fresh();
          pg8::Gemm g{WSP(WS_BA), WSP(WS_W13) + (size_t)l * 2 * DFF * D, T, 2 * DFF, D}; pg8::ORD_F13 S; S.init(T, 2 * DFF, G, bx);
          pg8::EpiFfn13P E{WSP(WS_HID), SSQP(2 * l + 1), SHWP(SHW_13 + (size_t)l * NBB * 2 * DFF)};
          pg8::gemm_phase<pg8::EpiFfn13P, pg8::ORD_F13, true, true>(lds, g, S, E, TID);
          }
        GRID_BAR();
        { kaptr_t ka = ka_fresh();
          pg8::Gemm g{WSP(WS_HID), WSP(WS_W2) + (size_t)l * D * DFF, T, D, DFF}; pg8::ORD_F2 S; S.init(T, D, G, bx);
          pg8::EpiResidP E{(bf16_t*)(arg_out(ka) + O_Y) + D, MODL(l) + 5 * D, l < 3 ? WSP(WS_HN) : nullptr, GMP(l < 3 ? 2 * l + 2 : 0), l == 1 ? WSP(WS_BA) : nullptr, arg_in(ka, 22), SSQP(2 * l + 2)};
          pg8::gemm_phase<pg8::EpiResidP, pg8::ORD_F2, true, true>(lds, g, S, E, TID); }
        GRID_BAR();
    }
    { kaptr_t ka = ka_fresh(); final_pass(arg_out(ka) + O_Y, arg_in(ka, 31), SSQP(8), GW, NGW, LANE); }
}

extern "C" void kernel_launch(void* const* d_in, const int* in_sizes, int n_in, void* d_out, int out_size, void* d_ws, size_t ws_size, hipStream_t stream) {
    (void)in_sizes; (void)out_size;
    static int grid = 0;
    if (grid == 0) {
        if (n_in != 32 || ws_size < WS_END) { fprintf(stderr, "kernel_launch: unexpected n_in %d / ws %zu\n", n_in, ws_size); grid = -1; return; }
        int dev = 0, cus = 0, per_cu = 0;
        if (hipGetDevice(&dev) != hipSuccess || hipDeviceGetAttribute(&cus, hipDeviceAttributeMultiprocessorCount, dev) != hipSuccess) { grid = -1; return; }
        if (hipFuncSetAttribute((const void*)mega_fwd, hipFuncAttributeMaxDynamicSharedMemorySize, LDS_BYTES) != hipSuccess) { fprintf(stderr, "kernel_launch: hipFuncSetAttribute failed\n"); grid = -1; return; }
        if (hipOccupancyMaxActiveBlocksPerMultiprocessor(&per_cu, (const void*)mega_fwd, NWAVES * 64, LDS_BYTES) != hipSuccess || per_cu < 1) fprintf(stderr, "kernel_launch: occupancy query says %d\n", per_cu);
        (void)hipGetLastError();
        grid = cus;
    }
    if (grid < 0) return;
    if (hipMemsetAsync((char*)d_ws + WS_CTL, 0, CTL_ZERO_BYTES, stream) != hipSuccess) return;
    Args a{};
    for (int i = 0; i < 32; ++i) a.in[i] = (const float*)d_in[i];
    a.out = (float*)d_out; a.ws = (unsigned char*)d_ws;
    hipLaunchKernelGGL(mega_fwd, dim3(grid), dim3(NWAVES * 64), LDS_BYTES, stream, a);
}
```

Before: 13.18 ms.

## Fold KV RMSNorm gain into weights and read residual directly in KV GEMM

```diff
diff --git a/kernel.hip b/kernel.hip
--- a/kernel.hip
+++ b/kernel.hip
@@ -57,7 +57,7 @@
 constexpr size_t WS_SHW = 1442 * MiB;
 constexpr size_t SHW_GI = 0, SHW_Q = 2 * 48 * 4096, SHW_13 = SHW_Q + 2 * 48 * 2048;
 constexpr size_t WS_END = 1458 * MiB;
-constexpr int EPI_LDS_OFF = 139264 + 2048, EPI_LDS_HALF = 6144;
+constexpr int EPI_LDS_OFF = 139264 + 2048, EPI_LDS_HALF = 8192;
 constexpr int CW_BAR = 4096;
 
 __device__ __forceinline__ float bf2f(bf16_t b) { return __uint_as_float(((unsigned)b) << 16); }
@@ -85,7 +85,7 @@
 __host__ __device__ __forceinline__ int perm32(int rho) { const int n = rho >> 4, i = rho & 15; return 8 * (i >> 2) + 4 * n + (i & 3); }
 
 struct Unit { int pm, pn; };
-struct Gemm { const bf16_t* A; const bf16_t* Bt; int M, N, K; };
+struct Gemm { const bf16_t* A; const bf16_t* Bt; int M, N, K; int lda; };
 
 template <int WG  > struct StaticOrderT {
     int nM, nN, nwg, G, c;
@@ -138,42 +138,48 @@
     lo[0] = __uint_as_float(w.x << 16); lo[1] = __uint_as_float(w.x & 0xffff0000u); lo[2] = __uint_as_float(w.y << 16); lo[3] = __uint_as_float(w.y & 0xffff0000u);
     hi[0] = __uint_as_float(w.z << 16); hi[1] = __uint_as_float(w.z & 0xffff0000u); hi[2] = __uint_as_float(w.w << 16); hi[3] = __uint_as_float(w.w & 0xffff0000u); }
 __device__ __forceinline__ void resid_body(const f32x4 (&acc)[2][2][4][2], int row0  , int col0  , int fq,
-                                           bf16_t* __restrict__ x, const float* __restrict__ gvec, bf16_t* __restrict__ xg, const float* __restrict__ gm, bf16_t* __restrict__ xkv, const float* __restrict__ gkv, ssq_t* __restrict__ ssq) {
-#pragma unroll
-    for (int ai = 0; ai < 2; ++ai) { const int bb = row_bb(row0 + ai * HALF);
-        f32x4 g[2][2], q[2][2]; u32x4 xw[4][2];
+                                           bf16_t* __restrict__ x, bf16_t* __restrict__ xg, ssq_t* __restrict__ ssq,
+                                           PG8_LAS unsigned char* area  , int lcol0  , int wr) {
+    u32x4 xw[2][4][2];
+#pragma unroll
+    for (int ai = 0; ai < 2; ++ai)
+#pragma unroll
+        for (int m = 0; m < 4; ++m)
+#pragma unroll
+            for (int bj = 0; bj < 2; ++bj) xw[ai][m][bj] = *(const u32x4*)((const char*)x + ((unsigned)(row0 + ai * HALF + m * 16) * (unsigned)(XPITCH * 2) + (unsigned)((col0 + bj * HALF) * 2)));
+    asm volatile("s_waitcnt vmcnt(0)" ::: "memory");
+#pragma unroll
+    for (int ai = 0; ai < 2; ++ai) {
+        f32x4 g[2][2], q[2][2];
 #pragma unroll
         for (int bj = 0; bj < 2; ++bj)
 #pragma unroll
-            for (int n = 0; n < 2; ++n) { g[bj][n] = *(const f32x4*)(gvec + (size_t)bb * MODW + col0 + bj * HALF + 4 * n); q[bj][n] = xg ? *(const f32x4*)(gm + (size_t)bb * D + col0 + bj * HALF + 4 * n) : (f32x4){0.f, 0.f, 0.f, 0.f}; }
-#pragma unroll
-        for (int m = 0; m < 4; ++m)
-#pragma unroll
-            for (int bj = 0; bj < 2; ++bj) xw[m][bj] = *(const u32x4*)(x + (size_t)(row0 + ai * HALF + m * 16) * XPITCH + col0 + bj * HALF);
-        asm volatile("s_waitcnt vmcnt(0)" ::: "memory");
+            for (int n = 0; n < 2; ++n) { g[bj][n] = *(const PG8_LAS f32x4*)(area + (ai * 2 + wr) * 1024 + (lcol0 + bj * HALF + 4 * n) * 4); q[bj][n] = *(const PG8_LAS f32x4*)(area + 4096 + (ai * 2 + wr) * 1024 + (lcol0 + bj * HALF + 4 * n) * 4); }
 #pragma unroll
         for (int m = 0; m < 4; ++m) { const int row = row0 + ai * HALF + m * 16; float s = 0.f;
 #pragma unroll
-            for (int bj = 0; bj < 2; ++bj) { f32x4 o0, o1; unpack8(xw[m][bj], o0, o1); o0 = o0 + g[bj][0] * acc[ai][bj][m][0]; o1 = o1 + g[bj][1] * acc[ai][bj][m][1];
-                const u32x4 pw = pack8(o0, o1); *(u32x4*)(x + (size_t)row * XPITCH + col0 + bj * HALF) = pw;
+            for (int bj = 0; bj < 2; ++bj) { f32x4 o0, o1; unpack8(xw[ai][m][bj], o0, o1); o0 = o0 + g[bj][0] * acc[ai][bj][m][0]; o1 = o1 + g[bj][1] * acc[ai][bj][m][1];
+                const u32x4 pw = pack8(o0, o1); *(u32x4*)((char*)x + ((unsigned)row * (unsigned)(XPITCH * 2) + (unsigned)((col0 + bj * HALF) * 2))) = pw;
                 unpack8(pw, o0, o1);
                 s += sq4(o0) + sq4(o1);
-                if (xg) *(u32x4*)(xg + (size_t)row * D + col0 + bj * HALF) = pack8(o0 * q[bj][0], o1 * q[bj][1]);
-                if (xkv) *(u32x4*)(xkv + (size_t)row * D + col0 + bj * HALF) = pack8(o0 * *(const f32x4*)(gkv + col0 + bj * HALF), o1 * *(const f32x4*)(gkv + col0 + bj * HALF + 4)); }
+                *(u32x4*)((char*)xg + ((unsigned)row * (unsigned)(D * 2) + (unsigned)((col0 + bj * HALF) * 2))) = pack8(o0 * q[bj][0], o1 * q[bj][1]); }
             s += __int_as_float(__builtin_amdgcn_ds_swizzle(__float_as_int(s), 0x401f));
             { auto r2 = __builtin_amdgcn_permlane32_swap(__float_as_uint(s), __float_as_uint(s), false, false); s = __uint_as_float(r2[0]) + __uint_as_float(r2[1]); }
-            if (fq == 0) __hip_atomic_fetch_add(ssq + row, ssq_fix(s), __ATOMIC_RELAXED, __HIP_MEMORY_SCOPE_AGENT); }
+            if (fq == 0) __hip_atomic_fetch_add((ssq_t*)((char*)ssq + (unsigned)row * 8u), ssq_fix(s), __ATOMIC_RELAXED, __HIP_MEMORY_SCOPE_AGENT); }
     }
 }
 struct EpiResidP {
     static constexpr bool PERM = true, AFTER_DRAIN = false;
     bf16_t* x; const float* gvec;
     bf16_t* xg; const float* gm;
-    bf16_t* xkv; const float* gkv;
     ssq_t* ssq;
-    __device__ __forceinline__ void prefetch(PG8_LAS unsigned char*, const Unit&, int, int) const {}
-    __device__ __forceinline__ void operator()(const f32x4 (&acc)[2][2][4][2], const Unit& u, int wr, int wc, int fr, int fq, PG8_LAS unsigned char*) const {
-        resid_body(acc, u.pm * BM + wr * 64 + fr, u.pn * BM + wc * 32 + 8 * fq, fq, x, gvec, xg, gm, xkv, gkv, ssq);
+    __device__ __forceinline__ void prefetch(PG8_LAS unsigned char* area, const Unit& u, int wid, int lane) const {
+        const int k = wid & 3, bb = row_bb(u.pm * BM + (k >> 1) * HALF + (k & 1) * 64);
+        if (wid < 4) dma1k(gvec + (size_t)bb * MODW + u.pn * BM + 4 * lane, area + k * 1024);
+        else dma1k(gm + (size_t)bb * D + u.pn * BM + 4 * lane, area + 4096 + k * 1024);
+    }
+    __device__ __forceinline__ void operator()(const f32x4 (&acc)[2][2][4][2], const Unit& u, int wr, int wc, int fr, int fq, PG8_LAS unsigned char* area) const {
+        resid_body(acc, u.pm * BM + wr * 64 + fr, u.pn * BM + wc * 32 + 8 * fq, fq, x, xg, ssq, area, wc * 32 + 8 * fq, wr);
     }
 };
 __device__ __forceinline__ void gatein_body(const f32x4 (&acc)[2][2][4][2], int row0, int n0  , bool isx, bf16_t* __restrict__ gate, bf16_t* __restrict__ xb, float* __restrict__ convp, float* __restrict__ convs,
@@ -296,14 +302,14 @@
 __device__ __forceinline__ void gemm_phase(PG8_LAS unsigned char* lds, const Gemm g, const Sched& S, const Epi& E, int tid_in) {
     int tid_ = tid_in; asm volatile("" : "+v"(tid_));
     const int tid = tid_, wid = __builtin_amdgcn_readfirstlane(tid >> 6), lane = tid & 63, wr = wid >> 2, wc = wid & 3, fr = lane & 15, fq = lane >> 4;
-    const int K = g.K, nt = K / BK;
+    const int K = g.K, nt = K / BK, LDA = g.lda ? g.lda : g.K;
     unsigned voffA[2], voffB[2];
 #pragma unroll
     for (int i = 0; i < 2; ++i) { int R, C; stage_rc(tid * 16 + i * 8192, R, C); const int Rb = Epi::PERM ? ((R & ~31) + perm32(R & 31)) : R;
-        voffA[i] = (unsigned)(R * K + C) * 2u; voffB[i] = (unsigned)(Rb * K + C) * 2u; }
+        voffA[i] = (unsigned)(R * LDA + C) * 2u; voffB[i] = (unsigned)(Rb * K + C) * 2u; }
     const size_t kstep = (size_t)(BK * 2);
-    const size_t hstep = (size_t)HALF * K * 2;
-    const size_t tstep = 2 * hstep;
+    const size_t hstepA = (size_t)HALF * LDA * 2, hstepB = (size_t)HALF * K * 2;
+    const size_t tstepA = 2 * hstepA, tstepB = 2 * hstepB;
     const unsigned ldsw = (unsigned)wid * 1024u;
     const int aoff = lds_byte(wr * 64 + fr, fq * 8), boff = lds_byte(wc * 32 + fr, fq * 8);
 #define PG8_SA(b, h) (((b) * 2 + (h)) * HTB)
@@ -331,24 +337,24 @@
 #pragma unroll
                 for (int n = 0; n < 2; ++n) acc[a][b][m][n] = (f32x4){0.f, 0.f, 0.f, 0.f};
     bf16x8 At[4][2], B0[2][2], B1[2][2];
-    const char* cA = (const char*)g.A + (size_t)cur.pm * tstep; const char* cB = (const char*)g.Bt + (size_t)cur.pn * tstep;
+    const char* cA = (const char*)g.A + (size_t)cur.pm * tstepA; const char* cB = (const char*)g.Bt + (size_t)cur.pn * tstepB;
     S.a_ready(cur);
     if constexpr (SP2) {
-        PG8_STAGE(PG8_SB(0, 0), cB, voffB); PG8_STAGE(PG8_SB(0, 1), cB + hstep, voffB); PG8_STAGE(PG8_SA(0, 0), cA, voffA); PG8_STAGE(PG8_SA(0, 1), cA + hstep, voffA);
+        PG8_STAGE(PG8_SB(0, 0), cB, voffB); PG8_STAGE(PG8_SB(0, 1), cB + hstepB, voffB); PG8_STAGE(PG8_SA(0, 0), cA, voffA); PG8_STAGE(PG8_SA(0, 1), cA + hstepA, voffA);
         if (wr == 1) PG8_BAR;
         PG8_WAIT_V(2); PG8_BAR;
-        PG8_STAGE(PG8_SB(1, 0), cB + kstep, voffB); PG8_STAGE(PG8_SA(1, 0), cA + kstep, voffA); PG8_STAGE(PG8_SB(1, 1), cB + hstep + kstep, voffB);
+        PG8_STAGE(PG8_SB(1, 0), cB + kstep, voffB); PG8_STAGE(PG8_SA(1, 0), cA + kstep, voffA); PG8_STAGE(PG8_SB(1, 1), cB + hstepB + kstep, voffB);
         PG8_WAIT_V(6); PG8_BAR;
     } else {
-        PG8_STAGE(PG8_SB(0, 0), cB, voffB); PG8_STAGE(PG8_SA(0, 0), cA, voffA); PG8_STAGE(PG8_SB(0, 1), cB + hstep, voffB); PG8_STAGE(PG8_SA(0, 1), cA + hstep, voffA);
+        PG8_STAGE(PG8_SB(0, 0), cB, voffB); PG8_STAGE(PG8_SA(0, 0), cA, voffA); PG8_STAGE(PG8_SB(0, 1), cB + hstepB, voffB); PG8_STAGE(PG8_SA(0, 1), cA + hstepA, voffA);
         if (wr == 1) PG8_BAR;
         PG8_WAIT_V(4); PG8_BAR;
-        PG8_STAGE(PG8_SB(1, 0), cB + kstep, voffB); PG8_STAGE(PG8_SA(1, 0), cA + kstep, voffA); PG8_STAGE(PG8_SB(1, 1), cB + hstep + kstep, voffB);
+        PG8_STAGE(PG8_SB(1, 0), cB + kstep, voffB); PG8_STAGE(PG8_SA(1, 0), cA + kstep, voffA); PG8_STAGE(PG8_SB(1, 1), cB + hstepB + kstep, voffB);
         PG8_WAIT_V(6); PG8_BAR;
     }
     for (;;) {
         const bool has_next = S.next(ui + 1, nxt);
-        const char* nA = has_next ? (const char*)g.A + (size_t)nxt.pm * tstep : cA; const char* nB = has_next ? (const char*)g.Bt + (size_t)nxt.pn * tstep : cB;
+        const char* nA = has_next ? (const char*)g.A + (size_t)nxt.pm * tstepA : cA; const char* nB = has_next ? (const char*)g.Bt + (size_t)nxt.pn * tstepB : cB;
         PG8_LAS unsigned char* epi_lds = lds + EPI_LDS_OFF + (ui & 1) * EPI_LDS_HALF;
         E.prefetch(epi_lds, cur, wid, lane);
         for (int t = 0; t < nt; t += 2) {
@@ -358,35 +364,36 @@
             const char* a3 = a2 + kstep; const char* b3 = b2 + kstep;
             if (last && has_next) S.a_ready(nxt);
             if constexpr (SP2) {
-            PG8_LDB(B0, 0, 0); PG8_LDB(B1, 0, 1); PG8_SCHED; PG8_LDA(At, 0, 0); PG8_STAGE(PG8_SA(1, 1), a1 + hstep, voffA);
+            PG8_LDB(B0, 0, 0); PG8_LDB(B1, 0, 1); PG8_SCHED; PG8_LDA(At, 0, 0); PG8_STAGE(PG8_SA(1, 1), a1 + hstepA, voffA);
             PG8_WAIT_V(8); PG8_WAIT_L(0); PG8_BAR; PG8_MMA(0, 0, At, B0); PG8_MMA(0, 1, At, B1); PG8_BAR; PG8_SCHED;
-            PG8_LDA(At, 0, 1); PG8_STAGE(PG8_SB(0, 0), b2, voffB); PG8_STAGE(PG8_SB(0, 1), b2 + hstep, voffB); PG8_STAGE(PG8_SA(0, 0), a2, voffA);
+            PG8_LDA(At, 0, 1); PG8_STAGE(PG8_SB(0, 0), b2, voffB); PG8_STAGE(PG8_SB(0, 1), b2 + hstepB, voffB); PG8_STAGE(PG8_SA(0, 0), a2, voffA);
             PG8_WAIT_V(8); PG8_WAIT_L(0); PG8_BAR; PG8_MMA(1, 0, At, B0); PG8_MMA(1, 1, At, B1); PG8_BAR; PG8_SCHED;
-            PG8_LDB(B0, 1, 0); PG8_LDB(B1, 1, 1); PG8_SCHED; PG8_LDA(At, 1, 0); PG8_STAGE(PG8_SA(0, 1), a2 + hstep, voffA);
+            PG8_LDB(B0, 1, 0); PG8_LDB(B1, 1, 1); PG8_SCHED; PG8_LDA(At, 1, 0); PG8_STAGE(PG8_SA(0, 1), a2 + hstepA, voffA);
             PG8_WAIT_V(8); PG8_WAIT_L(0); PG8_BAR; PG8_MMA(0, 0, At, B0); PG8_MMA(0, 1, At, B1); PG8_BAR; PG8_SCHED;
-            PG8_LDA(At, 1, 1); PG8_STAGE(PG8_SB(1, 0), b3, voffB); PG8_STAGE(PG8_SB(1, 1), b3 + hstep, voffB); PG8_STAGE(PG8_SA(1, 0), a3, voffA);
+            PG8_LDA(At, 1, 1); PG8_STAGE(PG8_SB(1, 0), b3, voffB); PG8_STAGE(PG8_SB(1, 1), b3 + hstepB, voffB); PG8_STAGE(PG8_SA(1, 0), a3, voffA);
             PG8_WAIT_V(8); PG8_WAIT_L(0); PG8_BAR; PG8_MMA(1, 0, At, B0); PG8_MMA(1, 1, At, B1); PG8_BAR; PG8_SCHED;
             } else {
-            PG8_LDB(B0, 0, 0); PG8_SCHED; PG8_LDA(At, 0, 0); PG8_STAGE(PG8_SA(1, 1), a1 + hstep, voffA);
+            PG8_LDB(B0, 0, 0); PG8_SCHED; PG8_LDA(At, 0, 0); PG8_STAGE(PG8_SA(1, 1), a1 + hstepA, voffA);
             PG8_WAIT_L(8); PG8_BAR; PG8_WAIT_L(0); PG8_MMA(0, 0, At, B0); PG8_BAR; PG8_SCHED;
             PG8_LDB(B1, 0, 1); PG8_STAGE(PG8_SB(0, 0), b2, voffB);
             PG8_BAR; PG8_WAIT_L(0); PG8_MMA(0, 1, At, B1); PG8_BAR;
             PG8_LDA(At, 0, 1); PG8_STAGE(PG8_SA(0, 0), a2, voffA);
             PG8_BAR; PG8_WAIT_L(0); PG8_MMA(1, 0, At, B0); PG8_BAR; PG8_SCHED;
-            PG8_STAGE(PG8_SB(0, 1), b2 + hstep, voffB);
+            PG8_STAGE(PG8_SB(0, 1), b2 + hstepB, voffB);
             PG8_WAIT_V(6); PG8_BAR; PG8_MMA(1, 1, At, B1); PG8_BAR;
-            PG8_LDB(B0, 1, 0); PG8_SCHED; PG8_LDA(At, 1, 0); PG8_STAGE(PG8_SA(0, 1), a2 + hstep, voffA);
+            PG8_LDB(B0, 1, 0); PG8_SCHED; PG8_LDA(At, 1, 0); PG8_STAGE(PG8_SA(0, 1), a2 + hstepA, voffA);
             PG8_WAIT_L(8); PG8_BAR; PG8_WAIT_L(0); PG8_MMA(0, 0, At, B0); PG8_BAR; PG8_SCHED;
             PG8_LDB(B1, 1, 1); PG8_STAGE(PG8_SB(1, 0), b3, voffB);
             PG8_BAR; PG8_WAIT_L(0); PG8_MMA(0, 1, At, B1); PG8_BAR;
             PG8_LDA(At, 1, 1); PG8_STAGE(PG8_SA(1, 0), a3, voffA);
             PG8_BAR; PG8_WAIT_L(0); PG8_MMA(1, 0, At, B0); PG8_BAR; PG8_SCHED;
-            PG8_STAGE(PG8_SB(1, 1), b3 + hstep, voffB);
+            PG8_STAGE(PG8_SB(1, 1), b3 + hstepB, voffB);
             PG8_WAIT_V(6); PG8_BAR; PG8_MMA(1, 1, At, B1); PG8_BAR;
             }
         }
         if constexpr (ALIGN_EPI) { if (wr == 0) PG8_BAR; }
-        if constexpr (!Epi::AFTER_DRAIN) { E(acc, cur, wr, wc, fr, fq, epi_lds); S.done(cur); }
+        if constexpr (!Epi::AFTER_DRAIN) { int ln_; asm volatile("v_mbcnt_lo_u32_b32 %0, -1, 0\n\tv_mbcnt_hi_u32_b32 %0, -1, %0" : "=v"(ln_));
+            E(acc, cur, wr, wc, ln_ & 15, ln_ >> 4, epi_lds); S.done(cur); }
         if (!has_next) break;
 #pragma unroll
         for (int a = 0; a < 2; ++a)
@@ -736,7 +743,7 @@
 constexpr int NWAVES = 8;
 constexpr int RING_BYTES = 139264;
 constexpr int MISC_OFF = RING_BYTES + 320;
-constexpr int LDS_BYTES = 155648;
+constexpr int LDS_BYTES = 159744;
 static_assert(EPI_LDS_OFF >= MISC_OFF + 256 && EPI_LDS_OFF + 2 * EPI_LDS_HALF <= LDS_BYTES, "epilogue prefetch area inside the LDS allocation");
 using pg8::bf16_t;
 
@@ -759,11 +766,14 @@
 __device__ __forceinline__ float* arg_out(kaptr_t ka) { return *(float* const __attribute__((address_space(4)))*)(ka + 8 * 32); }
 __device__ __forceinline__ unsigned char* arg_ws(kaptr_t ka) { return *(unsigned char* const __attribute__((address_space(4)))*)(ka + 8 * 33); }
 #define GAS __attribute__((address_space(1)))
-struct TItem { const GAS float* W; GAS bf16_t* WT; int K, N, mode, off, item; };
+struct TItem { const GAS float* W; GAS bf16_t* WT; const GAS float* kscale  ; int K, N, mode, off, item; };
 __device__ __forceinline__ void t_load(const TItem& t, float (&v)[32], int lane) {
     const int nblk = t.N / 32, kb = t.item / nblk, nb = t.item % nblk; const GAS float* p = t.W + (size_t)(64 * kb + (lane >> 5)) * t.N + 32 * nb + (lane & 31);
 #pragma unroll
     for (int i = 0; i < 32; ++i) v[i] = p[(size_t)(2 * i) * t.N];
+    if (t.kscale) { const GAS float* ks = t.kscale + 64 * kb + (lane >> 5);
+#pragma unroll
+        for (int i = 0; i < 32; ++i) v[i] *= ks[2 * i]; }
 }
 __device__ __forceinline__ void t_finish(const TItem& t, const float (&v)[32], LAS float* scr, int lane) {
     const int nblk = t.N / 32, kb = t.item / nblk, nb = t.item % nblk, k0 = 64 * kb, n0 = 32 * nb;
@@ -782,14 +792,14 @@
 constexpr int T_I2 = (DFF / 64) * 64;
 constexpr int T_S0 = 6 * T_IB, T_S1 = T_S0 + 4 * T_IB, T_S2 = T_S1 + 2 * T_IB, T_S3 = T_S2 + 32 * 32, T_S4 = T_S3 + 8 * T_I13, T_S5 = T_S4 + 4 * T_I2;
 __device__ __forceinline__ TItem t_decode(kaptr_t ka, int it) {
-    unsigned char* ws = arg_ws(ka); TItem t;
+    unsigned char* ws = arg_ws(ka); TItem t; t.kscale = nullptr;
     if (it < T_S0) { const int mi = it / T_IB, l = mi / 3, ty = mi % 3;
         t.W = (const GAS float*)((ty == 0 ? arg_in(ka, 13) : (ty == 1 ? arg_in(ka, 12) : arg_in(ka, 21))) + (size_t)l * D * D); t.WT = (GAS bf16_t*)(ty == 2 ? (bf16_t*)(ws + WS_WRGO) + (size_t)l * D * D : (bf16_t*)(ws + WS_WGI) + (size_t)l * 2 * D * D);
         t.K = D; t.N = D; t.mode = 0; t.off = ty == 1 ? D : 0; t.item = it % T_IB; }
     else if (it < T_S1) { const int q = it - T_S0, mi = q / T_IB, l = mi >> 1, ty = mi & 1;
         t.W = (const GAS float*)((ty == 0 ? arg_in(ka, 25) : arg_in(ka, 26)) + (size_t)l * D * D); t.WT = (GAS bf16_t*)((bf16_t*)(ws + (ty == 0 ? WS_WQ : WS_WO)) + (size_t)l * D * D); t.K = D; t.N = D; t.mode = 0; t.off = 0; t.item = q % T_IB; }
     else if (it < T_S2) { const int q = it - T_S1, ty = q / T_IB;
-        t.W = (const GAS float*)(ty == 0 ? arg_in(ka, 23) : arg_in(ka, 24)); t.WT = (GAS bf16_t*)((bf16_t*)(ws + WS_WKV)); t.K = D; t.N = D; t.mode = 0; t.off = ty == 0 ? 0 : D; t.item = q % T_IB; }
+        t.W = (const GAS float*)(ty == 0 ? arg_in(ka, 23) : arg_in(ka, 24)); t.WT = (GAS bf16_t*)((bf16_t*)(ws + WS_WKV)); t.kscale = (const GAS float*)arg_in(ka, 22);     t.K = D; t.N = D; t.mode = 0; t.off = ty == 0 ? 0 : D; t.item = q % T_IB; }
     else if (it < T_S3) { const int q = it - T_S2, mi = q / 32, ln = mi >> 1, ty = mi & 1;
         t.W = (const GAS float*)((ty == 0 ? arg_in(ka, 16) : arg_in(ka, 18)) + (size_t)ln * 256 * 256); t.WT = (GAS bf16_t*)((bf16_t*)(ws + WS_WAI) + (size_t)ln * 512 * 256); t.K = 256; t.N = 256; t.mode = 2; t.off = ty; t.item = q % 32; }
     else if (it < T_S4) { const int q = it - T_S3, mi = q / T_I13, l = mi >> 1, ty = mi & 1;
@@ -941,7 +951,7 @@
     }
 }
 
-#define fresh_tid() ({ int t_ = (wave_s_ << 6) | (int)__builtin_amdgcn_mbcnt_hi(~0u, __builtin_amdgcn_mbcnt_lo(~0u, 0u)); asm volatile("" : "+v"(t_)); t_; })
+#define fresh_tid() ({ int l_; asm volatile("v_mbcnt_lo_u32_b32 %0, -1, 0\n\tv_mbcnt_hi_u32_b32 %0, -1, %0" : "=v"(l_)); (wave_s_ << 6) | l_; })
 __device__ __forceinline__ int fresh_s(int v) { asm volatile("" : "+s"(v)); return v; }
 #define WSP(off) ((bf16_t*)(arg_ws(ka) + (off)))
 
@@ -996,11 +1006,11 @@
             GRID_BAR();
             { kaptr_t ka = ka_fresh();
               pg8::Gemm g{WSP(WS_HN), WSP(WS_WRGO) + (size_t)l * D * D, T, D, D}; pg8::ORD_R S; S.init(T, D, G, bx);
-              pg8::EpiResidP E{(bf16_t*)(arg_out(ka) + O_Y) + D, MODL(l) + 2 * D, WSP(WS_BA), GMP(2 * l + 1), nullptr, nullptr, SSQP(2 * l + 1)};
+              pg8::EpiResidP E{(bf16_t*)(arg_out(ka) + O_Y) + D, MODL(l) + 2 * D, WSP(WS_BA), GMP(2 * l + 1), SSQP(2 * l + 1)};
               pg8::gemm_phase<pg8::EpiResidP, pg8::ORD_R, true, true>(lds, g, S, E, TID); }
         } else {
             if (l == 2) { kaptr_t ka = ka_fresh();
-              pg8::Gemm g{WSP(WS_BA), WSP(WS_WKV), T, 2 * D, D}; pg8::ORD_KV S; S.init(T, 2 * D, G, bx);
+              pg8::Gemm g{(bf16_t*)(arg_out(ka) + O_Y) + D, WSP(WS_WKV), T, 2 * D, D, XPITCH}; pg8::ORD_KV S; S.init(T, 2 * D, G, bx);
               pg8::EpiKVP E{WSP(WS_BB), WSP(WS_BC), WSP(WS_KS), WSP(WS_VS), arg_out(ka), SSQP(4)};
               pg8::gemm_phase<pg8::EpiKVP, pg8::ORD_KV, true, true>(lds, g, S, E, TID); }
             { kaptr_t ka = ka_fresh();
@@ -1013,7 +1023,7 @@
             GRID_BAR();
             { kaptr_t ka = ka_fresh();
               pg8::Gemm g{WSP(WS_HN), WSP(WS_WO) + (size_t)(l - 2) * D * D, T, D, D}; pg8::ORD_R S; S.init(T, D, G, bx);
-              pg8::EpiResidP E{(bf16_t*)(arg_out(ka) + O_Y) + D, MODL(l) + 2 * D, WSP(WS_BA), GMP(2 * l + 1), nullptr, nullptr, SSQP(2 * l + 1)};
+              pg8::EpiResidP E{(bf16_t*)(arg_out(ka) + O_Y) + D, MODL(l) + 2 * D, WSP(WS_BA), GMP(2 * l + 1), SSQP(2 * l + 1)};
               pg8::gemm_phase<pg8::EpiResidP, pg8::ORD_R, true, true>(lds, g, S, E, TID); }
         }
         GRID_BAR();
@@ -1025,7 +1035,7 @@
         GRID_BAR();
         { kaptr_t ka = ka_fresh();
           pg8::Gemm g{WSP(WS_HID), WSP(WS_W2) + (size_t)l * D * DFF, T, D, DFF}; pg8::ORD_F2 S; S.init(T, D, G, bx);
-          pg8::EpiResidP E{(bf16_t*)(arg_out(ka) + O_Y) + D, MODL(l) + 5 * D, l < 3 ? WSP(WS_HN) : nullptr, GMP(l < 3 ? 2 * l + 2 : 0), l == 1 ? WSP(WS_BA) : nullptr, arg_in(ka, 22), SSQP(2 * l + 2)};
+          pg8::EpiResidP E{(bf16_t*)(arg_out(ka) + O_Y) + D, MODL(l) + 5 * D, WSP(WS_HN), GMP(l < 3 ? 2 * l + 2 : 0), SSQP(2 * l + 2)};
           pg8::gemm_phase<pg8::EpiResidP, pg8::ORD_F2, true, true>(lds, g, S, E, TID); }
         GRID_BAR();
     }
```

Result: no change. 13.18 ms (median of 2 runs) (+0.0%).
